# Optimization experiments

Hardware: AMD Instinct MI355X
Metric: run time of the kernel (lower is better)

Reference implementation:

```python
"""Hybrid decoder block (1 layer): macaron SwiGLU -> parallel [sliding-window GQA with sinks + T5 relative bias | HGRN2 gated linear recurrence] merged by per-channel sigmoid gates -> macaron SwiGLU -> gated per-layer input embedding -> final RMSNorm.

Inputs:  x (BATCH, SEQ, D_MODEL) float32, p (DEPTH, BATCH, SEQ, PLE_DIM) float32, plus parameters.
Output:  (BATCH, SEQ, D_MODEL).
All token mixing is causal (position t reads positions <= t).
"""
import jax, jax.numpy as jnp
from jax import lax
import numpy as np

D_MODEL = 1024
BATCH = 32
SEQ = 2048
DEPTH = 1

HEAD_DIM = 64
N_Q_HEADS = 8
N_KV_HEADS = 2
WINDOW = 128
ATT_BLOCK = 128
N_BUCKETS = 32
MAX_DISTANCE = 128
REC_HEADS = 4
REC_KEY_DIM = 128
REC_VAL_DIM = 128
REC_CHUNK = 64
D_FF = 2816
PLE_DIM = 256
EPS = 1e-6

ATT_Q_W = N_Q_HEADS * HEAD_DIM
ATT_KV_W = N_KV_HEADS * HEAD_DIM
REC_K_W = REC_HEADS * REC_KEY_DIM
REC_V_W = REC_HEADS * REC_VAL_DIM
IN_W = ATT_Q_W + 2 * ATT_KV_W + 2 * REC_K_W + 2 * REC_V_W + 2 * D_MODEL


def _split_points():
    widths = [ATT_Q_W, ATT_KV_W, ATT_KV_W, REC_K_W, REC_K_W, REC_V_W, REC_V_W, D_MODEL]
    return [int(v) for v in np.cumsum(widths)]


def rms_norm(x, g):
    xf = x.astype(jnp.float32)
    y = xf * lax.rsqrt(jnp.mean(xf * xf, axis=-1, keepdims=True) + EPS)
    return (y * g.astype(jnp.float32)).astype(x.dtype)


def swiglu(x, w_in, w_out):
    gate, up = jnp.split(x @ w_in, 2, axis=-1)
    return (jax.nn.silu(gate) * up) @ w_out


def t5_band_buckets():
    """Static causal T5 buckets and distances for the banded layout: query qi of block n
    against keys kj of blocks [n-1, n]; distance = (ATT_BLOCK + qi) - kj. Shapes [blk, 2*blk]."""
    qi = np.arange(ATT_BLOCK)[:, None] + ATT_BLOCK
    kj = np.arange(2 * ATT_BLOCK)[None, :]
    dist = qi - kj
    n = np.maximum(dist, 0)
    max_exact = N_BUCKETS // 2
    large = max_exact + (np.log(np.maximum(n, 1) / max_exact)
                         / np.log(MAX_DISTANCE / max_exact)
                         * (N_BUCKETS - max_exact)).astype(np.int32)
    large = np.minimum(large, N_BUCKETS - 1)
    bucket = np.where(n < max_exact, n, large).astype(np.int32)
    return bucket, dist.astype(np.int32)


def sliding_window_attention(q, k, v, rel_table, sinks):
    """q [B,S,Hq,dh], k/v [B,S,Hkv,dh], rel_table [N_BUCKETS,Hq], sinks [Hq] -> [B,S,Hq*dh]."""
    B, S = q.shape[0], q.shape[1]
    nb = S // ATT_BLOCK
    G = N_Q_HEADS // N_KV_HEADS
    qb = q.reshape(B, nb, ATT_BLOCK, N_KV_HEADS, G, HEAD_DIM)

    def band(t):
        t = t.reshape(B, nb, ATT_BLOCK, N_KV_HEADS, HEAD_DIM)
        prev = jnp.pad(t, ((0, 0), (1, 0), (0, 0), (0, 0), (0, 0)))[:, :-1]
        return jnp.concatenate([prev, t], axis=2)

    kb, vb = band(k), band(v)
    s = jnp.einsum('bnqhgd,bnkhd->bnhgqk', qb, kb).astype(jnp.float32) * (HEAD_DIM ** -0.5)
    bucket, dist = t5_band_buckets()
    bias = rel_table.astype(jnp.float32)[bucket]
    bias = bias.transpose(2, 0, 1).reshape(N_KV_HEADS, G, ATT_BLOCK, 2 * ATT_BLOCK)
    key_pos = (jnp.arange(nb)[:, None, None] * ATT_BLOCK - ATT_BLOCK
               + jnp.arange(2 * ATT_BLOCK)[None, None, :])
    dist_j = jnp.asarray(dist)[None]
    valid = (dist_j >= 0) & (dist_j < WINDOW) & (key_pos >= 0)
    s = jnp.where(valid[None, :, None, None], s + bias, -jnp.inf)
    sink = sinks.astype(jnp.float32).reshape(N_KV_HEADS, G, 1, 1)
    m = jnp.maximum(jnp.max(s, axis=-1, keepdims=True), sink)
    e = jnp.exp(s - m)
    probs = e / (jnp.sum(e, axis=-1, keepdims=True) + jnp.exp(sink - m))
    o = jnp.einsum('bnhgqk,bnkhd->bnqhgd', probs.astype(v.dtype), vb)
    return o.reshape(B, S, ATT_Q_W)


def hgrn2_recurrence(q, f_logit, i, lb):
    """HGRN2: f = lb + (1-lb)*sigmoid(f_logit); S_t = diag(f_t) S_{t-1} + (1-f_t) i_t^T; o_t = S_t^T q_t.
    q, f_logit [B,S,H,dk], i [B,S,H,dv], lb [H*dk]. Chunkwise over REC_CHUNK positions."""
    B, S = q.shape[0], q.shape[1]
    nc = S // REC_CHUNK
    lbf = lb.astype(jnp.float32).reshape(REC_HEADS, REC_KEY_DIM)
    f = lbf + (1.0 - lbf) * jax.nn.sigmoid(f_logit.astype(jnp.float32))
    log_f = jnp.log(f)
    k = 1.0 - f

    def to_chunks(t):
        return t.reshape(B, nc, REC_CHUNK, REC_HEADS, t.shape[-1]).transpose(1, 0, 3, 2, 4)

    qc = to_chunks(q.astype(jnp.float32))
    kc = to_chunks(k)
    vc = to_chunks(i.astype(jnp.float32))
    gc = to_chunks(log_f)
    causal = jnp.tril(jnp.ones((REC_CHUNK, REC_CHUNK), dtype=bool))[:, :, None]

    def step(state, inp):
        qt, kt, vt, gt = inp
        b = jnp.cumsum(gt, axis=2)
        diff = b[:, :, :, None, :] - b[:, :, None, :, :]
        decay = jnp.exp(jnp.where(causal, diff, -jnp.inf))
        attn = jnp.einsum('bhtd,bhsd,bhtsd->bhts', qt, kt, decay)
        o = (jnp.einsum('bhts,bhsv->bhtv', attn, vt)
             + jnp.einsum('bhtd,bhdv->bhtv', qt * jnp.exp(b), state))
        b_last = b[:, :, -1:, :]
        new_state = (jnp.exp(b_last[:, :, 0, :])[..., None] * state
                     + jnp.einsum('bhsd,bhsv->bhdv', kt * jnp.exp(b_last - b), vt))
        return new_state, o

    s0 = jnp.zeros((B, REC_HEADS, REC_KEY_DIM, REC_VAL_DIM), jnp.float32)
    _, o = lax.scan(step, s0, (qc, kc, vc, gc))
    return o.transpose(1, 0, 3, 2, 4).reshape(B, S, REC_HEADS, REC_VAL_DIM).astype(q.dtype)


def setup_inputs(seed: int = 0) -> dict:
    key = jax.random.key(seed)
    ks = jax.random.split(key, 24)
    f32 = jnp.float32

    def nrm(k, shape, scale):
        return jax.random.normal(k, shape, f32) * scale

    def gain(k, shape):
        return 1.0 + 0.05 * jax.random.normal(k, shape, f32)

    return {
        "x": nrm(ks[0], (BATCH, SEQ, D_MODEL), 1.0),
        "p": nrm(ks[1], (DEPTH, BATCH, SEQ, PLE_DIM), 1.0),
        "rel_bias": nrm(ks[2], (N_BUCKETS, N_Q_HEADS), 0.5),
        "lb_param": nrm(ks[3], (DEPTH + 1, REC_K_W), 1.0),
        "norm_ffn1": gain(ks[4], (DEPTH, D_MODEL)),
        "w_ffn1_in": nrm(ks[5], (DEPTH, D_MODEL, 2 * D_FF), D_MODEL ** -0.5),
        "w_ffn1_out": nrm(ks[6], (DEPTH, D_FF, D_MODEL), D_FF ** -0.5),
        "norm_mix": gain(ks[7], (DEPTH, D_MODEL)),
        "w_in": nrm(ks[8], (DEPTH, D_MODEL, IN_W), D_MODEL ** -0.5),
        "attn_sinks": nrm(ks[9], (DEPTH, N_Q_HEADS), 1.0),
        "rec_norm": gain(ks[10], (DEPTH, REC_VAL_DIM)),
        "w_att_proj": nrm(ks[11], (DEPTH, ATT_Q_W, D_MODEL), ATT_Q_W ** -0.5),
        "w_rec_proj": nrm(ks[12], (DEPTH, REC_V_W, D_MODEL), REC_V_W ** -0.5),
        "w_out": nrm(ks[13], (DEPTH, D_MODEL, D_MODEL), D_MODEL ** -0.5),
        "norm_ffn2": gain(ks[14], (DEPTH, D_MODEL)),
        "w_ffn2_in": nrm(ks[15], (DEPTH, D_MODEL, 2 * D_FF), D_MODEL ** -0.5),
        "w_ffn2_out": nrm(ks[16], (DEPTH, D_FF, D_MODEL), D_FF ** -0.5),
        "norm_ple": gain(ks[17], (DEPTH, D_MODEL)),
        "w_ple_gate": nrm(ks[18], (DEPTH, D_MODEL, D_MODEL), D_MODEL ** -0.5),
        "w_ple_proj": nrm(ks[19], (DEPTH, PLE_DIM, D_MODEL), PLE_DIM ** -0.5),
        "norm_final": gain(ks[20], (D_MODEL,)),
    }


def reference(x, p, rel_bias, lb_param, norm_ffn1, w_ffn1_in, w_ffn1_out, norm_mix, w_in,
              attn_sinks, rec_norm, w_att_proj, w_rec_proj, w_out, norm_ffn2, w_ffn2_in,
              w_ffn2_out, norm_ple, w_ple_gate, w_ple_proj, norm_final):
    B, S = x.shape[0], x.shape[1]
    lower_bounds = jnp.cumsum(jax.nn.softmax(lb_param.astype(jnp.float32), axis=0), axis=0)
    splits = _split_points()
    h = x
    for layer in range(DEPTH):
        h = h + 0.5 * swiglu(rms_norm(h, norm_ffn1[layer]), w_ffn1_in[layer], w_ffn1_out[layer])

        u = rms_norm(h, norm_mix[layer])
        proj = u @ w_in[layer]
        aq, ak, av, rq, rf, ri, rg, ga, gb = jnp.split(proj, splits, axis=-1)

        att = sliding_window_attention(
            aq.reshape(B, S, N_Q_HEADS, HEAD_DIM),
            ak.reshape(B, S, N_KV_HEADS, HEAD_DIM),
            av.reshape(B, S, N_KV_HEADS, HEAD_DIM),
            rel_bias, attn_sinks[layer])

        rec = hgrn2_recurrence(
            rq.reshape(B, S, REC_HEADS, REC_KEY_DIM),
            rf.reshape(B, S, REC_HEADS, REC_KEY_DIM),
            ri.reshape(B, S, REC_HEADS, REC_VAL_DIM),
            lower_bounds[layer])
        rec = rms_norm(rec, rec_norm[layer]).reshape(B, S, REC_V_W) * jax.nn.sigmoid(rg)

        y_a = att @ w_att_proj[layer]
        y_b = rec @ w_rec_proj[layer]
        merged = jax.nn.sigmoid(ga) * y_a + jax.nn.sigmoid(gb) * y_b
        h = h + merged @ w_out[layer]

        h = h + 0.5 * swiglu(rms_norm(h, norm_ffn2[layer]), w_ffn2_in[layer], w_ffn2_out[layer])

        gate = jax.nn.sigmoid(rms_norm(h, norm_ple[layer]) @ w_ple_gate[layer])
        h = h + gate * (p[layer] @ w_ple_proj[layer])
    return rms_norm(h, norm_final)
```

## Files before the change

kernel.hip:

```cpp
#include <hip/hip_runtime.h>
#include <hip/hip_cooperative_groups.h>
#include <cstdio>
#include <cstdint>
namespace cg = cooperative_groups;
namespace pg8 {
#define PG8_LAS __attribute__((address_space(3)))
typedef unsigned short bf16_t;
typedef short bf16x8 __attribute__((ext_vector_type(8)));
typedef float f32x4 __attribute__((ext_vector_type(4)));
typedef unsigned u32x4 __attribute__((ext_vector_type(4)));
constexpr int BM = 256, BK = 64, HALF = 128, HTB = HALF * BK * 2  , STAGE_BYTES = 8 * HTB, NXCD = 8, WGM = 8;

__host__ __device__ __forceinline__ int lds_byte(int r, int c) { const int st = (r >> 4) * 2 + (c >> 5), rr = r & 15, cc = c & 31, ob = rr * 64 + cc * 2; return st * 1024 + (ob ^ (((ob >> 9) & 1) << 5)); }
__host__ __device__ __forceinline__ void stage_rc(int b, int& R, int& C) { const int st = b / 1024, sb = b % 1024, swz = sb ^ (((sb >> 9) & 1) << 5); R = (st >> 1) * 16 + swz / 64; C = (st & 1) * 32 + (swz % 64) / 2; }
__host__ __device__ __forceinline__ int perm32(int rho) { const int n = rho >> 4, i = rho & 15; return 8 * (i >> 2) + 4 * n + (i & 3); }

struct Unit { int pm, pn; };
struct Gemm { const bf16_t* A; const bf16_t* Bt; int M, N, K; };

struct StaticOrder {
    int nM, nN, nwg, G, c;
    __host__ __device__ void init(int M, int N, int G_, int c_) { nM = M / BM; nN = N / BM; nwg = nM * nN; G = G_; c = c_; }
    __host__ __device__ bool next(int i, Unit& u) const {
        const long L = (long)i * G + c; if (L >= nwg) return false;
        int wgid = (int)L; { const int q = nwg / NXCD, r = nwg % NXCD, xcd = wgid % NXCD, off = wgid / NXCD; wgid = (xcd < r ? xcd * (q + 1) : r * (q + 1) + (xcd - r) * q) + off; }
        const int nig = WGM * nN, gid = wgid / nig, fm = gid * WGM, gsz = (nM - fm) < WGM ? (nM - fm) : WGM;
        u.pm = fm + ((wgid % nig) % gsz); u.pn = (wgid % nig) / gsz; return true;
    }
    __device__ __forceinline__ void a_ready(const Unit&) const {}
    __device__ __forceinline__ void done(const Unit&) const {}
};

__device__ __forceinline__ unsigned cvt_pk_bf16(float lo, float hi) { unsigned r; asm volatile("v_cvt_pk_bf16_f32 %0, %1, %2" : "=v"(r) : "v"(lo), "v"(hi)); return r; }
typedef float f32x2 __attribute__((ext_vector_type(2)));
__device__ __forceinline__ float sigm(float x) { return __builtin_amdgcn_rcpf(1.0f + __builtin_amdgcn_exp2f(-1.44269504f * x)); }
__device__ __forceinline__ float bflo(unsigned w) { return __uint_as_float(w << 16); }
__device__ __forceinline__ float bfhi(unsigned w) { return __uint_as_float(w & 0xffff0000u); }
constexpr float RMS_EPS = 1e-6f;

struct EpiSwiglu {
    static constexpr bool PERM = true, AFTER_DRAIN = false, ROWSTAT = true;
    bf16_t* O; const float* ss;
    __device__ __forceinline__ void operator()(const f32x4 (&acc)[2][2][4][2], const Unit& u, int wr, int wc, int fr, int fq, const PG8_LAS float* rs, PG8_LAS float* xch, int tid) const {
        const int row0 = u.pm * BM + wr * 64 + fr, col0 = u.pn * 128 + wc * 32 + 8 * fq;
        float rv[2][4];
#pragma unroll
        for (int ai = 0; ai < 2; ++ai)
#pragma unroll
            for (int m = 0; m < 4; ++m) { const f32x4 q4 = *(const PG8_LAS f32x4*)(rs + (ai * HALF + wr * 64 + m * 16 + fr) * 4); rv[ai][m] = (q4[0] + q4[1]) + (q4[2] + q4[3]); }
#pragma unroll
        for (int ai = 0; ai < 2; ++ai)
#pragma unroll
            for (int m = 0; m < 4; ++m) {
                const int row = row0 + ai * HALF + m * 16;
                const float rinv = __builtin_amdgcn_rsqf(rv[ai][m] * (1.0f / 1024.0f) + RMS_EPS);
                const float nrl = -1.44269504f * rinv, rsq2 = rinv * rinv;
                unsigned ww[4];
#pragma unroll
                for (int n = 0; n < 2; ++n) {
                    const f32x4 ag = acc[ai][0][m][n], au = acc[ai][1][m][n];
                    const f32x4 t = ag * nrl;
                    f32x4 e; e[0] = __builtin_amdgcn_exp2f(t[0]); e[1] = __builtin_amdgcn_exp2f(t[1]); e[2] = __builtin_amdgcn_exp2f(t[2]); e[3] = __builtin_amdgcn_exp2f(t[3]);
                    const f32x4 d = e + 1.0f;
                    f32x4 r; r[0] = __builtin_amdgcn_rcpf(d[0]); r[1] = __builtin_amdgcn_rcpf(d[1]); r[2] = __builtin_amdgcn_rcpf(d[2]); r[3] = __builtin_amdgcn_rcpf(d[3]);
                    const f32x4 a = (ag * au) * (r * rsq2);
                    ww[2 * n] = cvt_pk_bf16(a[0], a[1]); ww[2 * n + 1] = cvt_pk_bf16(a[2], a[3]);
                }
                u32x4 w; w.x = ww[0]; w.y = ww[1]; w.z = ww[2]; w.w = ww[3];
                *(u32x4*)(O + (size_t)row * 2816 + col0) = w;
            }
    }
};

#define UNPK8(V_, lo4, hi4) do { const u32x4 v__ = (V_); lo4 = (f32x4){bflo(v__.x), bfhi(v__.x), bflo(v__.y), bfhi(v__.y)}; hi4 = (f32x4){bflo(v__.z), bfhi(v__.z), bflo(v__.w), bfhi(v__.w)}; } while (0)
#define SUMSQ8(a, b) (((a)[0] * (a)[0] + (a)[1] * (a)[1]) + ((a)[2] * (a)[2] + (a)[3] * (a)[3]) + ((b)[0] * (b)[0] + (b)[1] * (b)[1]) + ((b)[2] * (b)[2] + (b)[3] * (b)[3]))
template <bool BASE_F32> struct EpiRes {
    static constexpr bool PERM = true, AFTER_DRAIN = false, ROWSTAT = false;
    const float* base; bf16_t* hb; float* ssout; float alpha;
    __device__ __forceinline__ void operator()(const f32x4 (&acc)[2][2][4][2], const Unit& u, int wr, int wc, int fr, int fq, const PG8_LAS float* rs, PG8_LAS float* xch, int tid) const {
        const int row0 = u.pm * BM + wr * 64 + fr, col0 = u.pn * BM + wc * 32 + 8 * fq;
        if constexpr (!BASE_F32) {
            u32x4 pw[2][4][2];
#pragma unroll
            for (int ai = 0; ai < 2; ++ai)
#pragma unroll
                for (int m = 0; m < 4; ++m)
#pragma unroll
                    for (int bj = 0; bj < 2; ++bj) pw[ai][m][bj] = *(const u32x4*)(hb + (size_t)(row0 + ai * HALF + m * 16) * 1024 + col0 + bj * HALF);
#pragma unroll
            for (int ai = 0; ai < 2; ++ai)
#pragma unroll
                for (int m = 0; m < 4; ++m) {
                    const int row = row0 + ai * HALF + m * 16; float s = 0.f;
#pragma unroll
                    for (int bj = 0; bj < 2; ++bj) {
                        const size_t off = (size_t)row * 1024 + col0 + bj * HALF;
                        f32x4 b0, b1; UNPK8(pw[ai][m][bj], b0, b1);
                        const f32x4 o0 = b0 + acc[ai][bj][m][0] * alpha, o1 = b1 + acc[ai][bj][m][1] * alpha;
                        u32x4 w; w.x = cvt_pk_bf16(o0[0], o0[1]); w.y = cvt_pk_bf16(o0[2], o0[3]); w.z = cvt_pk_bf16(o1[0], o1[1]); w.w = cvt_pk_bf16(o1[2], o1[3]);
                        *(u32x4*)(hb + off) = w;
                        s += SUMSQ8(o0, o1);
                    }
                    s += __shfl_xor(s, 16); s += __shfl_xor(s, 32);
                    if (fq == 0) xch[(row - u.pm * BM) * 4 + wc] = s;
                }
        } else {
            f32x4 pb[2][2][2][2];
#define ER_LOAD(slot, g) do { _Pragma("unroll") for (int mm = 0; mm < 2; ++mm) _Pragma("unroll") for (int bj = 0; bj < 2; ++bj) { \
                const size_t off_ = (size_t)(row0 + ((g) >> 1) * HALF + (2 * ((g) & 1) + mm) * 16) * 1024 + col0 + bj * HALF; \
                pb[slot][mm][bj][0] = __builtin_nontemporal_load((const f32x4*)(base + off_)); pb[slot][mm][bj][1] = __builtin_nontemporal_load((const f32x4*)(base + off_ + 4)); } } while (0)
            ER_LOAD(0, 0);
#pragma unroll
            for (int g = 0; g < 4; ++g) {
                if (g + 1 < 4) ER_LOAD((g + 1) & 1, g + 1);
#pragma unroll
                for (int mm = 0; mm < 2; ++mm) {
                    const int ai = g >> 1, m = 2 * (g & 1) + mm; const int row = row0 + ai * HALF + m * 16; float s = 0.f;
#pragma unroll
                    for (int bj = 0; bj < 2; ++bj) {
                        const size_t off = (size_t)row * 1024 + col0 + bj * HALF;
                        const f32x4 o0 = pb[g & 1][mm][bj][0] + acc[ai][bj][m][0] * alpha, o1 = pb[g & 1][mm][bj][1] + acc[ai][bj][m][1] * alpha;
                        u32x4 w; w.x = cvt_pk_bf16(o0[0], o0[1]); w.y = cvt_pk_bf16(o0[2], o0[3]); w.z = cvt_pk_bf16(o1[0], o1[1]); w.w = cvt_pk_bf16(o1[2], o1[3]);
                        *(u32x4*)(hb + off) = w;
                        s += SUMSQ8(o0, o1);
                    }
                    s += __shfl_xor(s, 16); s += __shfl_xor(s, 32);
                    if (fq == 0) xch[(row - u.pm * BM) * 4 + wc] = s;
                }
            }
#undef ER_LOAD
        }
        asm volatile("s_waitcnt lgkmcnt(0)\n\ts_barrier" ::: "memory");
        if (tid < BM) { const f32x4 q4 = *(const PG8_LAS f32x4*)(xch + tid * 4); ssout[((size_t)u.pm * BM + tid) * 4 + u.pn] = (q4[0] + q4[1]) + (q4[2] + q4[3]); }
    }
};

struct EpiWin {
    static constexpr bool PERM = true, AFTER_DRAIN = false, ROWSTAT = true;
    const float* ss; const float* lbp; bf16_t *Q, *Kb, *VT, *RQ, *RG, *RIT, *SG, *GA, *GB;
    __device__ __forceinline__ void operator()(const f32x4 (&acc)[2][2][4][2], const Unit& u, int wr, int wc, int fr, int fq, const PG8_LAS float* rs, PG8_LAS float* xch, int tid) const {
        const int pn = u.pn, row0 = u.pm * BM + wr * 64 + fr, cl = wc * 32 + 8 * fq;
        int kind = 0; float scale = 1.f; bf16_t* dst = Q; int pitch = 512, cbase = 0; int trw = 0;
        if (pn < 2) { dst = Q; cbase = pn * 256; scale = 0.125f; }
        else if (pn == 2) { dst = Kb; pitch = 128; cbase = 0; }
        else if (pn < 5) { dst = RQ; cbase = (pn - 3) * 256; }
        else if (pn < 7) { dst = RG; cbase = (pn - 5) * 256; kind = 1; }
        else if (pn < 9) { dst = RIT; cbase = (pn - 7) * 256; trw = 512; }
        else if (pn < 11) { dst = SG; cbase = (pn - 9) * 256; kind = 2; }
        else if (pn < 15) { dst = GA; pitch = 1024; cbase = (pn - 11) * 256; kind = 2; }
        else { dst = GB; pitch = 1024; cbase = (pn - 15) * 256; kind = 2; }
        f32x4 lb[2][2];
#pragma unroll
        for (int bj = 0; bj < 2; ++bj)
#pragma unroll
            for (int n = 0; n < 2; ++n) lb[bj][n] = (f32x4){0.f, 0.f, 0.f, 0.f};
        if (kind == 1) {
#pragma unroll
            for (int bj = 0; bj < 2; ++bj)
#pragma unroll
                for (int n = 0; n < 2; ++n) {
                    const int c = cbase + bj * HALF + cl + 4 * n;
                    const f32x4 p0 = *(const f32x4*)(lbp + c), p1 = *(const f32x4*)(lbp + 512 + c);
#pragma unroll
                    for (int j = 0; j < 4; ++j) lb[bj][n][j] = sigm(p0[j] - p1[j]);
                }
        }
        float rv[2][4];
#pragma unroll
        for (int ai = 0; ai < 2; ++ai)
#pragma unroll
            for (int m = 0; m < 4; ++m) { const f32x4 q4 = *(const PG8_LAS f32x4*)(rs + (ai * HALF + wr * 64 + m * 16 + fr) * 4); rv[ai][m] = (q4[0] + q4[1]) + (q4[2] + q4[3]); }
#pragma unroll
        for (int ai = 0; ai < 2; ++ai)
#pragma unroll
            for (int m = 0; m < 4; ++m) {
                const int row = row0 + ai * HALF + m * 16;
                const float rinv = __builtin_amdgcn_rsqf(rv[ai][m] * (1.0f / 1024.0f) + RMS_EPS);
#pragma unroll
                for (int bj = 0; bj < 2; ++bj) {
                    f32x4 v[2];
#pragma unroll
                    for (int n = 0; n < 2; ++n) {
                        v[n] = acc[ai][bj][m][n] * rinv;
                        if (kind == 0) v[n] = v[n] * scale;
                        else {
#pragma unroll
                            for (int j = 0; j < 4; ++j) v[n][j] = sigm(v[n][j]);
                            if (kind == 1) {
#pragma unroll
                                for (int j = 0; j < 4; ++j) v[n][j] = __builtin_amdgcn_logf(lb[bj][n][j] + (1.0f - lb[bj][n][j]) * v[n][j]) * 0.69314718056f;
                            }
                        }
                    }
                    const bool tr = (trw != 0) || (pn == 2 && bj == 1);
                    if (!tr) {
                        u32x4 w; w.x = cvt_pk_bf16(v[0][0], v[0][1]); w.y = cvt_pk_bf16(v[0][2], v[0][3]); w.z = cvt_pk_bf16(v[1][0], v[1][1]); w.w = cvt_pk_bf16(v[1][2], v[1][3]);
                        *(u32x4*)(dst + (size_t)row * pitch + cbase + bj * HALF + cl) = w;
                    } else {
                        bf16_t* tb = (pn == 2) ? VT : RIT; const int cw = (pn == 2) ? 128 : 512; const int c0 = (pn == 2) ? cl : cbase + bj * HALF + cl;
                        bf16_t* p = tb + (((size_t)((row >> 11) * cw + c0)) << 11) + (row & 2047);
#pragma unroll
                        for (int n = 0; n < 2; ++n)
#pragma unroll
                            for (int j = 0; j < 4; ++j) p[(size_t)(4 * n + j) << 11] = (bf16_t)(cvt_pk_bf16(v[n][j], v[n][j]) & 0xffffu);
                    }
                }
            }
    }
};

template <bool ADD> struct EpiGate {
    static constexpr bool PERM = true, AFTER_DRAIN = false, ROWSTAT = false;
    const bf16_t* gate; bf16_t* MG;
    __device__ __forceinline__ void operator()(const f32x4 (&acc)[2][2][4][2], const Unit& u, int wr, int wc, int fr, int fq, const PG8_LAS float* rs, PG8_LAS float* xch, int tid) const {
        const int row0 = u.pm * BM + wr * 64 + fr, col0 = u.pn * BM + wc * 32 + 8 * fq;
        u32x4 gwb[2][2][2], pwb[2][2][2];
#define EG_LOAD(slot, g) do { _Pragma("unroll") for (int mm = 0; mm < 2; ++mm) _Pragma("unroll") for (int bj = 0; bj < 2; ++bj) { \
            const size_t off_ = (size_t)(row0 + ((g) >> 1) * HALF + (2 * ((g) & 1) + mm) * 16) * 1024 + col0 + bj * HALF; \
            gwb[slot][mm][bj] = *(const u32x4*)(gate + off_); if (ADD) pwb[slot][mm][bj] = *(const u32x4*)(MG + off_); } } while (0)
        EG_LOAD(0, 0);
#pragma unroll
        for (int g = 0; g < 4; ++g) {
            if (g + 1 < 4) EG_LOAD((g + 1) & 1, g + 1);
#pragma unroll
            for (int mm = 0; mm < 2; ++mm) {
                const int ai = g >> 1, m = 2 * (g & 1) + mm; const int row = row0 + ai * HALF + m * 16;
#pragma unroll
                for (int bj = 0; bj < 2; ++bj) {
                    const size_t off = (size_t)row * 1024 + col0 + bj * HALF;
                    f32x4 g0, g1; UNPK8(gwb[g & 1][mm][bj], g0, g1);
                    f32x4 o0 = g0 * acc[ai][bj][m][0], o1 = g1 * acc[ai][bj][m][1];
                    if (ADD) { f32x4 p0, p1; UNPK8(pwb[g & 1][mm][bj], p0, p1); o0 += p0; o1 += p1; }
                    u32x4 w; w.x = cvt_pk_bf16(o0[0], o0[1]); w.y = cvt_pk_bf16(o0[2], o0[3]); w.z = cvt_pk_bf16(o1[0], o1[1]); w.w = cvt_pk_bf16(o1[2], o1[3]);
                    *(u32x4*)(MG + off) = w;
                }
            }
        }
#undef EG_LOAD
    }
};

struct EpiStoreBf16 {
    static constexpr bool PERM = true, AFTER_DRAIN = false, ROWSTAT = false;
    bf16_t* T;
    __device__ __forceinline__ void operator()(const f32x4 (&acc)[2][2][4][2], const Unit& u, int wr, int wc, int fr, int fq, const PG8_LAS float* rs, PG8_LAS float* xch, int tid) const {
        const int row0 = u.pm * BM + wr * 64 + fr, col0 = u.pn * BM + wc * 32 + 8 * fq;
#pragma unroll
        for (int ai = 0; ai < 2; ++ai)
#pragma unroll
            for (int m = 0; m < 4; ++m) {
                const int row = row0 + ai * HALF + m * 16;
#pragma unroll
                for (int bj = 0; bj < 2; ++bj) {
                    const size_t off = (size_t)row * 1024 + col0 + bj * HALF;
                    const f32x4 a0 = acc[ai][bj][m][0], a1 = acc[ai][bj][m][1];
                    u32x4 w; w.x = cvt_pk_bf16(a0[0], a0[1]); w.y = cvt_pk_bf16(a0[2], a0[3]); w.z = cvt_pk_bf16(a1[0], a1[1]); w.w = cvt_pk_bf16(a1[2], a1[3]);
                    *(u32x4*)(T + off) = w;
                }
            }
    }
};

struct EpiPle2 {
    static constexpr bool PERM = true, AFTER_DRAIN = false, ROWSTAT = true;
    const float* ss; const bf16_t* T; const bf16_t* h3b; bf16_t* h4b; float* ssout;
    __device__ __forceinline__ void operator()(const f32x4 (&acc)[2][2][4][2], const Unit& u, int wr, int wc, int fr, int fq, const PG8_LAS float* rs, PG8_LAS float* xch, int tid) const {
        const int row0 = u.pm * BM + wr * 64 + fr, col0 = u.pn * BM + wc * 32 + 8 * fq;
        float rv[2][4];
#pragma unroll
        for (int ai = 0; ai < 2; ++ai)
#pragma unroll
            for (int m = 0; m < 4; ++m) { const f32x4 q4 = *(const PG8_LAS f32x4*)(rs + (ai * HALF + wr * 64 + m * 16 + fr) * 4); rv[ai][m] = (q4[0] + q4[1]) + (q4[2] + q4[3]); }
        u32x4 hwb[2][2], twb[2][2];
#define EP_LOAD(slot, g) do { _Pragma("unroll") for (int bj = 0; bj < 2; ++bj) { \
            const size_t off_ = (size_t)(row0 + ((g) >> 2) * HALF + ((g) & 3) * 16) * 1024 + col0 + bj * HALF; \
            hwb[slot][bj] = *(const u32x4*)(h3b + off_); twb[slot][bj] = *(const u32x4*)(T + off_); } } while (0)
        EP_LOAD(0, 0);
#pragma unroll
        for (int g = 0; g < 8; ++g) {
            if (g + 1 < 8) EP_LOAD((g + 1) & 1, g + 1);
            {
                const int ai = g >> 2, m = g & 3; const int row = row0 + ai * HALF + m * 16; float s = 0.f;
                const float rinv = __builtin_amdgcn_rsqf(rv[ai][m] * (1.0f / 1024.0f) + RMS_EPS);
#pragma unroll
                for (int bj = 0; bj < 2; ++bj) {
                    const size_t off = (size_t)row * 1024 + col0 + bj * HALF;
                    f32x4 b0, b1, t0, t1; UNPK8(hwb[g & 1][bj], b0, b1); UNPK8(twb[g & 1][bj], t0, t1);
                    f32x4 o0, o1;
#pragma unroll
                    for (int j = 0; j < 4; ++j) { o0[j] = b0[j] + sigm(acc[ai][bj][m][0][j] * rinv) * t0[j]; o1[j] = b1[j] + sigm(acc[ai][bj][m][1][j] * rinv) * t1[j]; }
                    u32x4 w; w.x = cvt_pk_bf16(o0[0], o0[1]); w.y = cvt_pk_bf16(o0[2], o0[3]); w.z = cvt_pk_bf16(o1[0], o1[1]); w.w = cvt_pk_bf16(o1[2], o1[3]);
                    *(u32x4*)(h4b + off) = w;
                    s += SUMSQ8(o0, o1);
                }
                s += __shfl_xor(s, 16); s += __shfl_xor(s, 32);
                if (fq == 0) xch[(row - u.pm * BM) * 4 + wc] = s;
            }
        }
#undef EP_LOAD
        asm volatile("s_waitcnt lgkmcnt(0)\n\ts_barrier" ::: "memory");
        if (tid < BM) { const f32x4 q4 = *(const PG8_LAS f32x4*)(xch + tid * 4); ssout[((size_t)u.pm * BM + tid) * 4 + u.pn] = (q4[0] + q4[1]) + (q4[2] + q4[3]); }
    }
};

template <class Epi, class Sched, bool ALIGN_EPI = false, bool SP2 = false>
__device__ __forceinline__ void gemm_phase(PG8_LAS unsigned char* lds, const Gemm g, const Sched& S, const Epi& E) {
    int tid_ = threadIdx.x; asm volatile("" : "+v"(tid_));
    const int tid = tid_, wid = __builtin_amdgcn_readfirstlane(tid >> 6), lane = tid & 63, wr = wid >> 2, wc = wid & 3, fr = lane & 15, fq = lane >> 4;
    const int K = g.K, nt = K / BK;
    unsigned voffA[2], voffB[2];
#pragma unroll
    for (int i = 0; i < 2; ++i) { int R, C; stage_rc(tid * 16 + i * 8192, R, C); const int Rb = Epi::PERM ? ((R & ~31) + perm32(R & 31)) : R;
        voffA[i] = (unsigned)(R * K + C) * 2u; voffB[i] = (unsigned)(Rb * K + C) * 2u; }
    const size_t kstep = (size_t)(BK * 2);
    const size_t hstep = (size_t)HALF * K * 2;
    const size_t tstep = 2 * hstep;
    const unsigned ldsw = (unsigned)wid * 1024u;
    const int aoff = lds_byte(wr * 64 + fr, fq * 8), boff = lds_byte(wc * 32 + fr, fq * 8);
#define PG8_SA(b, h) (((b) * 2 + (h)) * HTB)
#define PG8_SB(b, h) ((4 + (b) * 2 + (h)) * HTB)
#define PG8_STAGE(bufoff, gbase, voff) do { _Pragma("unroll") for (int _i = 0; _i < 2; ++_i) \
        __builtin_amdgcn_global_load_lds((const unsigned*)((const char*)(gbase) + (voff)[_i]), (PG8_LAS unsigned*)(lds + (bufoff) + ldsw + _i * 8192), 16, 0, 0); } while (0)
#define PG8_LDA(dst, b, h) do { _Pragma("unroll") for (int m = 0; m < 4; ++m) _Pragma("unroll") for (int k = 0; k < 2; ++k) dst[m][k] = *(const PG8_LAS bf16x8*)(lds + PG8_SA(b, h) + aoff + m * 2048 + k * 1024); } while (0)
#define PG8_LDB(dst, b, h) do { _Pragma("unroll") for (int n = 0; n < 2; ++n) _Pragma("unroll") for (int k = 0; k < 2; ++k) dst[n][k] = *(const PG8_LAS bf16x8*)(lds + PG8_SB(b, h) + boff + n * 2048 + k * 1024); } while (0)
#define PG8_MMA(ai, bj, At, Bt) do { __builtin_amdgcn_s_setprio(1); _Pragma("unroll") for (int m = 0; m < 4; ++m) _Pragma("unroll") for (int n = 0; n < 2; ++n) _Pragma("unroll") for (int k = 0; k < 2; ++k) \
        acc[ai][bj][m][n] = __builtin_amdgcn_mfma_f32_16x16x32_bf16(Bt[n][k], At[m][k], acc[ai][bj][m][n], 0, 0, 0); __builtin_amdgcn_s_setprio(0); } while (0)
#define PG8_WAIT_V(n) asm volatile("s_waitcnt vmcnt(" #n ")" ::: "memory")
#define PG8_WAIT_L(n) asm volatile("s_waitcnt lgkmcnt(" #n ")" ::: "memory")
#define PG8_BAR __builtin_amdgcn_s_barrier()
#define PG8_SCHED __builtin_amdgcn_sched_barrier(0)
    Unit cur, nxt; int ui = 0;
    if (!S.next(0, cur)) return;
#define PG8_ROWSTAT_DMA(unit_, ui_) do { if constexpr (Epi::ROWSTAT) { if (wid < 4) { unsigned keep_; const float* gp_ = E.ss + ((size_t)(unit_).pm * BM + wid * 64 + lane) * 4; \
        const unsigned dst_ = (unsigned)__builtin_amdgcn_readfirstlane((int)((unsigned)(size_t)lds + 133120u + (unsigned)((ui_) & 1) * 4096u + (unsigned)wid * 1024u)); \
        asm volatile("s_mov_b32 %0, m0\n\ts_mov_b32 m0, %2\n\ts_nop 0\n\tglobal_load_lds_dwordx4 %1, off\n\ts_mov_b32 m0, %0" : "=&s"(keep_) : "v"(gp_), "s"(dst_) : "memory"); } } } while (0)
    PG8_ROWSTAT_DMA(cur, 0);
    f32x4 acc[2][2][4][2];
#pragma unroll
    for (int a = 0; a < 2; ++a)
#pragma unroll
        for (int b = 0; b < 2; ++b)
#pragma unroll
            for (int m = 0; m < 4; ++m)
#pragma unroll
                for (int n = 0; n < 2; ++n) acc[a][b][m][n] = (f32x4){0.f, 0.f, 0.f, 0.f};
    bf16x8 At[4][2], B0[2][2], B1[2][2];
    const char* cA = (const char*)g.A + (size_t)cur.pm * tstep; const char* cB = (const char*)g.Bt + (size_t)cur.pn * tstep;
    S.a_ready(cur);
    if constexpr (SP2) {
        PG8_STAGE(PG8_SB(0, 0), cB, voffB); PG8_STAGE(PG8_SB(0, 1), cB + hstep, voffB); PG8_STAGE(PG8_SA(0, 0), cA, voffA); PG8_STAGE(PG8_SA(0, 1), cA + hstep, voffA);
        if (wr == 1) PG8_BAR;
        PG8_WAIT_V(2); PG8_BAR;
        PG8_STAGE(PG8_SB(1, 0), cB + kstep, voffB); PG8_STAGE(PG8_SA(1, 0), cA + kstep, voffA); PG8_STAGE(PG8_SB(1, 1), cB + hstep + kstep, voffB);
        PG8_WAIT_V(6); PG8_BAR;
    } else {
        PG8_STAGE(PG8_SB(0, 0), cB, voffB); PG8_STAGE(PG8_SA(0, 0), cA, voffA); PG8_STAGE(PG8_SB(0, 1), cB + hstep, voffB); PG8_STAGE(PG8_SA(0, 1), cA + hstep, voffA);
        if (wr == 1) PG8_BAR;
        PG8_WAIT_V(4); PG8_BAR;
        PG8_STAGE(PG8_SB(1, 0), cB + kstep, voffB); PG8_STAGE(PG8_SA(1, 0), cA + kstep, voffA); PG8_STAGE(PG8_SB(1, 1), cB + hstep + kstep, voffB);
        PG8_WAIT_V(6); PG8_BAR;
    }
    for (;;) {
        const bool has_next = S.next(ui + 1, nxt);
        const char* nA = has_next ? (const char*)g.A + (size_t)nxt.pm * tstep : cA; const char* nB = has_next ? (const char*)g.Bt + (size_t)nxt.pn * tstep : cB;
        for (int t = 0; t < nt; t += 2) {
            const bool last = (t == nt - 2);
            const char* a1 = cA + (size_t)(t + 1) * kstep;
            const char* a2 = last ? nA : cA + (size_t)(t + 2) * kstep; const char* b2 = last ? nB : cB + (size_t)(t + 2) * kstep;
            const char* a3 = a2 + kstep; const char* b3 = b2 + kstep;
            if (last && has_next) S.a_ready(nxt);
            if constexpr (SP2) {
            PG8_LDB(B0, 0, 0); PG8_LDB(B1, 0, 1); PG8_SCHED; PG8_LDA(At, 0, 0); PG8_STAGE(PG8_SA(1, 1), a1 + hstep, voffA);
            PG8_WAIT_V(8); PG8_WAIT_L(0); PG8_BAR; PG8_MMA(0, 0, At, B0); PG8_MMA(0, 1, At, B1); PG8_BAR; PG8_SCHED;
            PG8_LDA(At, 0, 1); PG8_STAGE(PG8_SB(0, 0), b2, voffB); PG8_STAGE(PG8_SB(0, 1), b2 + hstep, voffB); PG8_STAGE(PG8_SA(0, 0), a2, voffA);
            PG8_WAIT_V(8); PG8_WAIT_L(0); PG8_BAR; PG8_MMA(1, 0, At, B0); PG8_MMA(1, 1, At, B1); PG8_BAR; PG8_SCHED;
            PG8_LDB(B0, 1, 0); PG8_LDB(B1, 1, 1); PG8_SCHED; PG8_LDA(At, 1, 0); PG8_STAGE(PG8_SA(0, 1), a2 + hstep, voffA);
            PG8_WAIT_V(8); PG8_WAIT_L(0); PG8_BAR; PG8_MMA(0, 0, At, B0); PG8_MMA(0, 1, At, B1); PG8_BAR; PG8_SCHED;
            PG8_LDA(At, 1, 1); PG8_STAGE(PG8_SB(1, 0), b3, voffB); PG8_STAGE(PG8_SB(1, 1), b3 + hstep, voffB); PG8_STAGE(PG8_SA(1, 0), a3, voffA);
            PG8_WAIT_V(8); PG8_WAIT_L(0); PG8_BAR; PG8_MMA(1, 0, At, B0); PG8_MMA(1, 1, At, B1); PG8_BAR; PG8_SCHED;
            } else {
            PG8_LDB(B0, 0, 0); PG8_SCHED; PG8_LDA(At, 0, 0); PG8_STAGE(PG8_SA(1, 1), a1 + hstep, voffA);
            PG8_WAIT_L(8); PG8_BAR; PG8_WAIT_L(0); PG8_MMA(0, 0, At, B0); PG8_BAR; PG8_SCHED;
            PG8_LDB(B1, 0, 1); PG8_STAGE(PG8_SB(0, 0), b2, voffB);
            PG8_BAR; PG8_WAIT_L(0); PG8_MMA(0, 1, At, B1); PG8_BAR;
            PG8_LDA(At, 0, 1); PG8_STAGE(PG8_SA(0, 0), a2, voffA);
            PG8_BAR; PG8_WAIT_L(0); PG8_MMA(1, 0, At, B0); PG8_BAR; PG8_SCHED;
            PG8_STAGE(PG8_SB(0, 1), b2 + hstep, voffB);
            PG8_WAIT_V(6); PG8_BAR; PG8_MMA(1, 1, At, B1); PG8_BAR;
            PG8_LDB(B0, 1, 0); PG8_SCHED; PG8_LDA(At, 1, 0); PG8_STAGE(PG8_SA(0, 1), a2 + hstep, voffA);
            PG8_WAIT_L(8); PG8_BAR; PG8_WAIT_L(0); PG8_MMA(0, 0, At, B0); PG8_BAR; PG8_SCHED;
            PG8_LDB(B1, 1, 1); PG8_STAGE(PG8_SB(1, 0), b3, voffB);
            PG8_BAR; PG8_WAIT_L(0); PG8_MMA(0, 1, At, B1); PG8_BAR;
            PG8_LDA(At, 1, 1); PG8_STAGE(PG8_SA(1, 0), a3, voffA);
            PG8_BAR; PG8_WAIT_L(0); PG8_MMA(1, 0, At, B0); PG8_BAR; PG8_SCHED;
            PG8_STAGE(PG8_SB(1, 1), b3 + hstep, voffB);
            PG8_WAIT_V(6); PG8_BAR; PG8_MMA(1, 1, At, B1); PG8_BAR;
            }
        }
        if constexpr (ALIGN_EPI) { if (wr == 0) PG8_BAR; }
        if constexpr (!Epi::AFTER_DRAIN) { int t2_ = threadIdx.x; asm volatile("" : "+v"(t2_)); const int l2_ = t2_ & 63, w2_ = __builtin_amdgcn_readfirstlane(t2_ >> 6);
            E(acc, cur, w2_ >> 2, w2_ & 3, l2_ & 15, l2_ >> 4, (const PG8_LAS float*)(lds + 133120 + (ui & 1) * 4096), (PG8_LAS float*)(lds + 141312), t2_); S.done(cur); }
        if (!has_next) break;
#pragma unroll
        for (int a = 0; a < 2; ++a)
#pragma unroll
            for (int b = 0; b < 2; ++b)
#pragma unroll
                for (int m = 0; m < 4; ++m)
#pragma unroll
                    for (int n = 0; n < 2; ++n) acc[a][b][m][n] = (f32x4){0.f, 0.f, 0.f, 0.f};
        cur = nxt; cA = nA; cB = nB; ++ui;
        if constexpr (ALIGN_EPI) { if (wr == 1) PG8_BAR; }
        PG8_ROWSTAT_DMA(cur, ui);
    }
    PG8_WAIT_V(0);
    if constexpr (!ALIGN_EPI) { if (wr == 0) PG8_BAR; }
    PG8_BAR;
    if constexpr (Epi::AFTER_DRAIN) { E.fused(acc, cur, wr, wc, fr, fq, lds, wid, lane); S.done(cur); }
#undef PG8_SA
#undef PG8_SB
#undef PG8_STAGE
#undef PG8_LDA
#undef PG8_LDB
#undef PG8_MMA
#undef PG8_WAIT_V
#undef PG8_WAIT_L
#undef PG8_BAR
#undef PG8_SCHED
#undef PG8_ROWSTAT_DMA
}
}

constexpr int MTOK = 65536, DM = 1024, DFF = 2816, SEQL = 2048, NBATCH = 32, INW = 4864, PLE = 256;
constexpr int STAGGER_US = 2;
constexpr int LDS_BYTES = 147456;
#define LAS __attribute__((address_space(3)))
typedef unsigned short bf16_t;
typedef float f32x4 __attribute__((ext_vector_type(4)));
typedef unsigned u32x4 __attribute__((ext_vector_type(4)));
typedef unsigned u32x2 __attribute__((ext_vector_type(2)));

constexpr size_t MiB = 1u << 20;
constexpr size_t WS_SS = 948 * MiB;
constexpr size_t WS_BAR = 1536 * 1024;
constexpr int MISC_OFF = 132096;
constexpr size_t WS_W1IN = 2 * MiB;
constexpr size_t WS_W1OUT = WS_W1IN + (size_t)5632 * 1024 * 2;
constexpr size_t WS_WIN = WS_W1OUT + (size_t)1024 * 2816 * 2;
constexpr size_t WS_WATT = WS_WIN + (size_t)4864 * 1024 * 2;
constexpr size_t WS_WREC = WS_WATT + (size_t)1024 * 512 * 2;
constexpr size_t WS_WOUT = WS_WREC + (size_t)1024 * 512 * 2;
constexpr size_t WS_W2IN = WS_WOUT + (size_t)1024 * 1024 * 2;
constexpr size_t WS_W2OUT = WS_W2IN + (size_t)5632 * 1024 * 2;
constexpr size_t WS_WG = WS_W2OUT + (size_t)1024 * 2816 * 2;
constexpr size_t WS_WP = WS_WG + (size_t)1024 * 1024 * 2;
constexpr size_t WS_WEND = WS_WP + (size_t)1024 * 256 * 2;
static_assert(WS_WEND <= 52 * MiB, "weights");
constexpr size_t WS_HB = 52 * MiB;
constexpr size_t WS_PB = WS_HB + 128 * MiB;
constexpr size_t WS_ATT = WS_PB + 32 * MiB;
constexpr size_t WS_REC = WS_ATT + 64 * MiB;
constexpr size_t WS_A = WS_REC + 64 * MiB;
constexpr size_t WS_Q = WS_A;
constexpr size_t WS_K = WS_Q + 64 * MiB;
constexpr size_t WS_VT = WS_K + 16 * MiB;
constexpr size_t WS_RQ = WS_VT + 16 * MiB;
constexpr size_t WS_RG = WS_RQ + 64 * MiB;
constexpr size_t WS_RIT = WS_RG + 64 * MiB;
constexpr size_t WS_SG = WS_RIT + 64 * MiB;
constexpr size_t WS_GA = WS_SG + 64 * MiB;
constexpr size_t WS_GB = WS_GA + 128 * MiB;
constexpr size_t WS_END = WS_GB + 128 * MiB;
constexpr size_t WS_ACT = WS_A;
constexpr size_t WS_MG = WS_A;
constexpr size_t WS_T = WS_A;
static_assert(WS_END <= 948 * MiB && WS_SS + (size_t)5 * MTOK * 16 <= 1024 * MiB, "d_ws map");

__device__ __forceinline__ float bf2f(unsigned short b) { return __uint_as_float((unsigned)b << 16); }
__device__ __forceinline__ float bflo(unsigned w) { return __uint_as_float(w << 16); }
__device__ __forceinline__ float bfhi(unsigned w) { return __uint_as_float(w & 0xffff0000u); }
__device__ __forceinline__ unsigned pk2(float lo, float hi) { return pg8::cvt_pk_bf16(lo, hi); }
#define LDS_WAIT() asm volatile("s_waitcnt lgkmcnt(0)" ::: "memory")

__constant__ unsigned char T5_BUCKET[128] = {0, 1, 2, 3, 4, 5, 6, 7, 8, 9, 10, 11, 12, 13, 14, 15, 16, 16, 16, 17, 17, 18, 18, 18, 19, 19, 19, 20, 20, 20, 20, 21, 21, 21, 21, 22, 22, 22, 22, 22, 23, 23, 23, 23, 23, 23, 24, 24, 24, 24, 24, 24, 25, 25, 25, 25, 25, 25, 25, 26, 26, 26, 26, 26, 26, 26, 26, 27, 27, 27, 27, 27, 27, 27, 27, 27, 27, 28, 28, 28, 28, 28, 28, 28, 28, 28, 28, 29, 29, 29, 29, 29, 29, 29, 29, 29, 29, 29, 29, 30, 30, 30, 30, 30, 30, 30, 30, 30, 30, 30, 30, 30, 30, 31, 31, 31, 31, 31, 31, 31, 31, 31, 31, 31, 31, 31, 31, 31};

__device__ __forceinline__ void p0_transpose_item(const float* W, int K, int N, bf16_t* WT, const float* gain, int swz, LAS float* scr, int item, int lane) {
    const int nblk = N / 32, kb = item / nblk, nb = item % nblk, k0 = 64 * kb, n0 = 32 * nb;
    int drow0 = n0;
    if (swz) { const int up = n0 >= DFF ? 1 : 0; const int j = n0 - up * DFF; drow0 = 256 * (j >> 7) + (j & 127) + 128 * up; }
#pragma unroll
    for (int i = 0; i < 32; ++i) { const int kk = 2 * i + (lane >> 5); const float g = gain ? gain[k0 + kk] : 1.0f; scr[kk * 33 + (lane & 31)] = __builtin_nontemporal_load(W + (size_t)(k0 + kk) * N + n0 + (lane & 31)) * g; }
    LDS_WAIT(); asm volatile("" ::: "memory");
    const int c = lane & 7;
#pragma unroll
    for (int j = 0; j < 4; ++j) { const int n = (lane >> 3) + 8 * j; const LAS float* s = scr + (8 * c) * 33 + n;
        u32x4 o; o.x = pk2(s[0 * 33], s[1 * 33]); o.y = pk2(s[2 * 33], s[3 * 33]); o.z = pk2(s[4 * 33], s[5 * 33]); o.w = pk2(s[6 * 33], s[7 * 33]);
        *(u32x4*)(WT + (size_t)(drow0 + n) * K + k0 + 8 * c) = o; }
    LDS_WAIT(); asm volatile("" ::: "memory");
}

struct Args { const float* in[21]; float* out; unsigned char* ws; };

__device__ __forceinline__ void p0_prologue(const Args& a, LAS unsigned char* lds, int tid, int lane, int wave, int G) {
    unsigned char* ws = a.ws;
    LAS float* scr = (LAS float*)(lds + wave * 16384);
    const int gw = blockIdx.x * 8 + wave, NGW = G * 8;
    constexpr int I1 = 16 * 176, I2 = 44 * 32, I3 = 16 * 152, I4 = 8 * 32, I6 = 16 * 32, I10 = 4 * 32;
    constexpr int NITEMS = I1 + I2 + I3 + I4 + I4 + I6 + I1 + I2 + I6 + I10;
    float* ss = (float*)(ws + WS_SS);
    bf16_t* HB = (bf16_t*)(ws + WS_HB);
    for (int pass = 0; pass < 2; ++pass) {
    if ((pass ^ (wave & 1)) == 0) {
    for (int it = gw; it < NITEMS; it += NGW) {
        int r = it;
        if (r < I1) { p0_transpose_item(a.in[5], 1024, 5632, (bf16_t*)(ws + WS_W1IN), a.in[4], 1, scr, r, lane); continue; } r -= I1;
        if (r < I2) { p0_transpose_item(a.in[6], 2816, 1024, (bf16_t*)(ws + WS_W1OUT), nullptr, 0, scr, r, lane); continue; } r -= I2;
        if (r < I3) { p0_transpose_item(a.in[8], 1024, 4864, (bf16_t*)(ws + WS_WIN), a.in[7], 0, scr, r, lane); continue; } r -= I3;
        if (r < I4) { p0_transpose_item(a.in[11], 512, 1024, (bf16_t*)(ws + WS_WATT), nullptr, 0, scr, r, lane); continue; } r -= I4;
        if (r < I4) { p0_transpose_item(a.in[12], 512, 1024, (bf16_t*)(ws + WS_WREC), nullptr, 0, scr, r, lane); continue; } r -= I4;
        if (r < I6) { p0_transpose_item(a.in[13], 1024, 1024, (bf16_t*)(ws + WS_WOUT), nullptr, 0, scr, r, lane); continue; } r -= I6;
        if (r < I1) { p0_transpose_item(a.in[15], 1024, 5632, (bf16_t*)(ws + WS_W2IN), a.in[14], 1, scr, r, lane); continue; } r -= I1;
        if (r < I2) { p0_transpose_item(a.in[16], 2816, 1024, (bf16_t*)(ws + WS_W2OUT), nullptr, 0, scr, r, lane); continue; } r -= I2;
        if (r < I6) { p0_transpose_item(a.in[18], 1024, 1024, (bf16_t*)(ws + WS_WG), a.in[17], 0, scr, r, lane); continue; } r -= I6;
        p0_transpose_item(a.in[19], 256, 1024, (bf16_t*)(ws + WS_WP), nullptr, 0, scr, r, lane);
    }
    } else {
    for (int m = gw; m < MTOK; m += 4 * NGW) {
        f32x4 v[4][4]; float s[4];
#pragma unroll
        for (int q = 0; q < 4; ++q) { const int mq = (m + q * NGW < MTOK) ? m + q * NGW : m; const f32x4* xr = (const f32x4*)(a.in[0] + (size_t)mq * DM) + lane;
#pragma unroll
            for (int j = 0; j < 4; ++j) v[q][j] = __builtin_nontemporal_load(xr + 64 * j); }
#pragma unroll
        for (int q = 0; q < 4; ++q) { s[q] = 0.f;
#pragma unroll
            for (int j = 0; j < 4; ++j) s[q] += (v[q][j].x * v[q][j].x + v[q][j].y * v[q][j].y) + (v[q][j].z * v[q][j].z + v[q][j].w * v[q][j].w); }
#pragma unroll
        for (int o = 1; o < 64; o <<= 1) {
#pragma unroll
            for (int q = 0; q < 4; ++q) s[q] += __shfl_xor(s[q], o); }
#pragma unroll
        for (int q = 0; q < 4; ++q) { const int mq = m + q * NGW;
            if (mq < MTOK) { u32x2* o8 = (u32x2*)(HB + (size_t)mq * DM) + lane;
#pragma unroll
                for (int j = 0; j < 4; ++j) { u32x2 w; w.x = pk2(v[q][j].x, v[q][j].y); w.y = pk2(v[q][j].z, v[q][j].w); o8[64 * j] = w; }
                if (lane == 0) *(f32x4*)(ss + (size_t)mq * 4) = (f32x4){s[q], 0.f, 0.f, 0.f}; } }
    }
    }
    }
    const int gt = blockIdx.x * 512 + tid, NGT = G * 512;
    bf16_t* PB = (bf16_t*)(ws + WS_PB);
    for (int i = gt; i < MTOK * PLE / 8; i += 4 * NGT) {
        f32x4 p0[4], p1[4];
#pragma unroll
        for (int q = 0; q < 4; ++q) { const int iq = (i + q * NGT < MTOK * PLE / 8) ? i + q * NGT : i; p0[q] = __builtin_nontemporal_load((const f32x4*)a.in[1] + 2 * iq); p1[q] = __builtin_nontemporal_load((const f32x4*)a.in[1] + 2 * iq + 1); }
#pragma unroll
        for (int q = 0; q < 4; ++q) { const int iq = i + q * NGT;
            if (iq < MTOK * PLE / 8) { u32x4 w; w.x = pk2(p0[q].x, p0[q].y); w.y = pk2(p0[q].z, p0[q].w); w.z = pk2(p1[q].x, p1[q].y); w.w = pk2(p1[q].z, p1[q].w); ((u32x4*)PB)[iq] = w; } }
    }
}


struct PartOrder {
    pg8::StaticOrder S; int pm0;
    __device__ void init(int Mpart, int N, int G, int c, int pm0_) { S.init(Mpart, N, G, c); pm0 = pm0_; }
    __device__ bool next(int i, pg8::Unit& u) const { const bool r = S.next(i, u); u.pm += pm0; return r; }
    __device__ __forceinline__ void a_ready(const pg8::Unit&) const {}
    __device__ __forceinline__ void done(const pg8::Unit&) const {}
};

struct RevOrder {
    pg8::StaticOrder S; int nr;
    __device__ void init(int M, int N, int G, int c) { S.init(M, N, G, c); nr = (S.nwg + G - 1) / G; }
    __device__ bool next(int i, pg8::Unit& u) const { if (i >= nr) return false; return S.next(nr - 1 - i, u); }
    __device__ __forceinline__ void a_ready(const pg8::Unit&) const {}
    __device__ __forceinline__ void done(const pg8::Unit&) const {}
};
#define XB_TMO      128
#define XB_XCNT(j)  (256  + 64 * (j))
#define XB_XSUB(j)  (1280 + 64 * (j))
#define XB_XGEN(j)  (2304 + 64 * (j))
#define XB_TOP      3328
#define XB_TOPGEN   3392
#define XCD_BAR_WORDS 3456
#define XB_SPIN_CAP (1u << 18)

__device__ __forceinline__ unsigned xb_ld(unsigned* p)              { return __hip_atomic_load(p, __ATOMIC_RELAXED, __HIP_MEMORY_SCOPE_AGENT); }
__device__ __forceinline__ unsigned xb_add(unsigned* p, unsigned v) { return __hip_atomic_fetch_add(p, v, __ATOMIC_RELAXED, __HIP_MEMORY_SCOPE_AGENT); }
__device__ __forceinline__ unsigned xb_xcc_id() { return (unsigned)__builtin_amdgcn_s_getreg((3 << 11) | 20) & 0xFu; }
#define XB_SPIN(cond, bar) do { unsigned _sp = 0; while (cond) { __builtin_amdgcn_s_sleep(1); \
    if ((++_sp & 255u) == 0u) { if (xb_ld(&(bar)[XB_TMO])) break; if (_sp > XB_SPIN_CAP) { atomicAdd(&(bar)[XB_TMO], 1u); break; } } } } while (0)

struct XcdBarrier {
    unsigned* bar; unsigned x;
    volatile LAS unsigned* st;
};

__device__ __forceinline__ XcdBarrier xcd_barrier_post(unsigned* bar, volatile LAS unsigned* st) {
    XcdBarrier b; b.bar = bar; b.x = xb_xcc_id(); b.st = st;
    if (threadIdx.x == 0) (void)xb_add(&bar[XB_XCNT(b.x)], 1u);
    return b;
}
__device__ __forceinline__ void xcd_barrier_complete(unsigned* bar, unsigned x, unsigned& nloc, unsigned& nx) {
    const unsigned G = gridDim.x * gridDim.y * gridDim.z;
    unsigned sum, cnt, mine, sp = 0u;
    for (;;) {
        sum = 0u; cnt = 0u; mine = 0u;
#pragma unroll
        for (unsigned j = 0; j < 16; ++j) { const unsigned c = xb_ld(&bar[XB_XCNT(j)]); sum += c; cnt += (c > 0u) ? 1u : 0u; mine = (j == x) ? c : mine; }
        if (sum == G) break;
        __builtin_amdgcn_s_sleep(1);
        if ((++sp & 255u) == 0u) { if (xb_ld(&bar[XB_TMO])) break; if (sp > XB_SPIN_CAP) { atomicAdd(&bar[XB_TMO], 1u); break; } }
    }
    nloc = mine > 0u ? mine : 1u; nx = cnt > 0u ? cnt : 1u;
}

__device__ __forceinline__ void xcd_barrier(const XcdBarrier& b) {
    asm volatile("s_waitcnt vmcnt(0)" ::: "memory");
    __syncthreads();
    if (threadIdx.x == 0) {
        unsigned* bar = b.bar;
        __builtin_amdgcn_s_waitcnt(0);
        unsigned nloc = b.st[0], nx = b.st[1];
        if (nloc == 0u) { xcd_barrier_complete(bar, b.x, nloc, nx); b.st[0] = nloc; b.st[1] = nx; }
        const unsigned old = xb_add(&bar[XB_XSUB(b.x)], 1u);
        const unsigned gen = old / nloc;
        if (old + 1u == (gen + 1u) * nloc) {
            __builtin_amdgcn_fence(__ATOMIC_RELEASE, "agent");
            asm volatile("s_waitcnt vmcnt(0)" ::: "memory");
            const unsigned og = xb_add(&bar[XB_TOP], 1u);
            const unsigned tg = og / nx;
            if (og + 1u == (tg + 1u) * nx) xb_add(&bar[XB_TOPGEN], 1u);
            else XB_SPIN(xb_ld(&bar[XB_TOPGEN]) == tg, bar);
            __builtin_amdgcn_fence(__ATOMIC_ACQUIRE, "agent");
            xb_add(&bar[XB_XGEN(b.x)], 1u);
            asm volatile("s_waitcnt vmcnt(0)" ::: "memory");
        } else {
            XB_SPIN(xb_ld(&bar[XB_XGEN(b.x)]) == gen, bar);
            __builtin_amdgcn_fence(__ATOMIC_ACQUIRE, "agent");
            asm volatile("s_waitcnt vmcnt(0)" ::: "memory");
        }
    }
    __syncthreads();
}

__device__ __forceinline__ void xcd_group_barrier(const XcdBarrier& b) {
    asm volatile("s_waitcnt vmcnt(0)" ::: "memory");
    __syncthreads();
    if (threadIdx.x == 0) {
        unsigned* bar = b.bar;
        __builtin_amdgcn_s_waitcnt(0);
        unsigned nloc = b.st[0], nx = b.st[1];
        if (nloc == 0u) { xcd_barrier_complete(bar, b.x, nloc, nx); b.st[0] = nloc; b.st[1] = nx; }
        const unsigned old = xb_add(&bar[XB_XSUB(b.x)], 1u);
        const unsigned gen = old / nloc;
        if (old + 1u == (gen + 1u) * nloc) xb_add(&bar[XB_XGEN(b.x)], 1u);
        else XB_SPIN(xb_ld(&bar[XB_XGEN(b.x)]) == gen, bar);
        __builtin_amdgcn_fence(__ATOMIC_ACQUIRE, "agent");
        asm volatile("s_waitcnt vmcnt(0)" ::: "memory");
    }
    __syncthreads();
}
typedef short bf16x8 __attribute__((ext_vector_type(8)));
typedef float f32x16 __attribute__((ext_vector_type(16)));
typedef float f32x2_t __attribute__((ext_vector_type(2)));
typedef __bf16 bf16x2_t __attribute__((ext_vector_type(2)));
__device__ __forceinline__ unsigned cvtpk_s(float lo, float hi) { f32x2_t v = {lo, hi}; bf16x2_t b = __builtin_convertvector(v, bf16x2_t); return __builtin_bit_cast(unsigned, b); }
__device__ __forceinline__ float ex(float x) { return __builtin_amdgcn_exp2f(x * 1.44269504f); }
#define LBAR() asm volatile("s_waitcnt lgkmcnt(0)\n\ts_barrier" ::: "memory")
#define MFMA32(a, b, c) __builtin_amdgcn_mfma_f32_32x32x16_bf16((a), (b), (c), 0, 0, 0)
__device__ __forceinline__ int crow(int r, int hi) { return (r & 3) + 8 * (r >> 2) + 4 * hi; }
__device__ __forceinline__ bf16x8 pack8(const f32x16& x, int s) {
    u32x4 p; p.x = cvtpk_s(x[8 * s], x[8 * s + 1]); p.y = cvtpk_s(x[8 * s + 2], x[8 * s + 3]); p.z = cvtpk_s(x[8 * s + 4], x[8 * s + 5]); p.w = cvtpk_s(x[8 * s + 6], x[8 * s + 7]);
    return __builtin_bit_cast(bf16x8, p);
}
__device__ __forceinline__ bf16x8 ld2x8(const LAS unsigned char* p) {
    const u32x2 lo = *(const LAS u32x2*)p, hi = *(const LAS u32x2*)(p + 16);
    u32x4 v; v.x = lo.x; v.y = lo.y; v.z = hi.x; v.w = hi.y; return __builtin_bit_cast(bf16x8, v);
}

__device__ __forceinline__ void attn_mfma_units(LAS unsigned char* lds, int u0, int ustride, int nunits, const bf16_t* Q, const bf16_t* Kb, const bf16_t* VT, const float* relb, const float* sinks, bf16_t* ATT, int tid) {
    constexpr int KP = 144, VP = 520;
    constexpr float LOG2E = 1.44269504f;
    LAS unsigned char* Ks = lds; LAS unsigned char* Vs = lds + 256 * KP; LAS float* ext = (LAS float*)(lds + 256 * KP + 64 * VP);
    const int lane = tid & 63, wv = tid >> 6, g = wv >> 1, l32 = lane & 31, hi = lane >> 5;
    const int skey = tid >> 1, shalf = tid & 1, sd = tid >> 3, sseg = tid & 7;
    u32x4 kw[4], vw[4];
#define AT_LOAD(u_) do { const int b_ = (u_) >> 5, n_ = ((u_) >> 1) & 15, hk_ = (u_) & 1; \
        const int kpos_ = n_ * 128 - 128 + skey, vpos_ = n_ * 128 - 128 + sseg * 32; \
        const u32x4* ks_ = (const u32x4*)(Kb + (size_t)(b_ * SEQL + (kpos_ < 0 ? 0 : kpos_)) * 128 + hk_ * 64 + shalf * 32); \
        const u32x4* vs_ = (const u32x4*)(VT + ((size_t)((b_ * 2 + hk_) * 64 + sd) << 11) + (vpos_ < 0 ? 0 : vpos_)); \
        _Pragma("unroll") for (int i = 0; i < 4; ++i) { kw[i] = ks_[i]; vw[i] = vs_[i]; } \
        if (kpos_ < 0) { _Pragma("unroll") for (int i = 0; i < 4; ++i) kw[i] = (u32x4){0u, 0u, 0u, 0u}; } \
        if (vpos_ < 0) { _Pragma("unroll") for (int i = 0; i < 4; ++i) vw[i] = (u32x4){0u, 0u, 0u, 0u}; } } while (0)
    if (u0 < nunits) AT_LOAD(u0);
    for (int unit = u0; unit < nunits; unit += ustride) {
        const int b = unit >> 5, n = (unit >> 1) & 15, hk = unit & 1, head = hk * 4 + g;
        {   LAS u32x4* d = (LAS u32x4*)(Ks + skey * KP + shalf * 64);
#pragma unroll
            for (int i = 0; i < 4; ++i) d[i] = kw[i];
            LAS u32x2* dd = (LAS u32x2*)(Vs + sd * VP + sseg * 64);
#pragma unroll
            for (int i = 0; i < 4; ++i) { u32x2 a; a.x = vw[i].x; a.y = vw[i].y; u32x2 c; c.x = vw[i].z; c.y = vw[i].w; dd[2 * i] = a; dd[2 * i + 1] = c; }
            for (int i = tid; i < 4 * 192; i += 512) { const int gg = i / 192, dist = i % 192 - 32;
                ext[i] = (dist >= 0 && dist < 128) ? relb[(int)T5_BUCKET[dist & 127] * 8 + hk * 4 + gg] * LOG2E : -INFINITY; }
        }
        bf16x8 qc[2][4];
#pragma unroll
        for (int sb = 0; sb < 2; ++sb) { const size_t row_ = (size_t)b * SEQL + n * 128 + 32 * (2 * (wv & 1) + sb) + l32;
#pragma unroll
            for (int ds = 0; ds < 4; ++ds) qc[sb][ds] = *(const bf16x8*)(Q + row_ * 512 + head * 64 + 16 * ds + 8 * hi); }
        LBAR();
        if (unit + ustride < nunits) AT_LOAD(unit + ustride);
        const float sink = sinks[head] * LOG2E;
        const LAS float* ex0 = ext + g * 192 + l32 - 4 * hi;
#pragma unroll
        for (int sb = 0; sb < 2; ++sb) {
            const int a = 2 * (wv & 1) + sb;
            const size_t row = (size_t)b * SEQL + n * 128 + 32 * a + l32;
            f32x16 S[5];
            {   bf16x8 kfr[2][4];
#pragma unroll
                for (int ds = 0; ds < 4; ++ds) kfr[0][ds] = *(const LAS bf16x8*)(Ks + (32 * a + l32) * KP + (16 * ds + 8 * hi) * 2);
#pragma unroll
                for (int t = 0; t < 5; ++t) {
                    if (t + 1 < 5) {
#pragma unroll
                        for (int ds = 0; ds < 4; ++ds) kfr[(t + 1) & 1][ds] = *(const LAS bf16x8*)(Ks + (32 * (a + t + 1) + l32) * KP + (16 * ds + 8 * hi) * 2);
                    }
                    f32x16 acc;
#pragma unroll
                    for (int r = 0; r < 16; ++r) acc[r] = 0.f;
#pragma unroll
                    for (int ds = 0; ds < 4; ++ds) acc = MFMA32(kfr[t & 1][ds], qc[sb][ds], acc);
                    S[t] = acc;
                }
            }
            float mx = sink;
#pragma unroll
            for (int t = 0; t < 5; ++t) {
                const bool dead = (n == 0) && (a + t < 4);
#pragma unroll
                for (int r = 0; r < 16; ++r) {
                    float sv = __builtin_fmaf(S[t][r], LOG2E, ex0[160 - 32 * t - (r & 3) - 8 * (r >> 2)]);
                    sv = dead ? -INFINITY : sv;
                    S[t][r] = sv; mx = fmaxf(mx, sv);
                }
            }
            mx = fmaxf(mx, __shfl_xor(mx, 32));
            float l = 0.f;
#pragma unroll
            for (int t = 0; t < 5; ++t)
#pragma unroll
                for (int r = 0; r < 16; ++r) { const float p = __builtin_amdgcn_exp2f(S[t][r] - mx); S[t][r] = p; l += p; }
            l += __shfl_xor(l, 32); l += __builtin_amdgcn_exp2f(sink - mx);
            f32x16 O[2];
#pragma unroll
            for (int dt = 0; dt < 2; ++dt)
#pragma unroll
                for (int r = 0; r < 16; ++r) O[dt][r] = 0.f;
            {   bf16x8 vfr[2][4];
#pragma unroll
                for (int i = 0; i < 4; ++i) vfr[0][i] = ld2x8(Vs + (l32 + 32 * (i & 1)) * VP + (32 * a + 16 * (i >> 1) + 4 * hi) * 2);
#pragma unroll
                for (int t = 0; t < 5; ++t) {
                    if (t + 1 < 5) {
#pragma unroll
                        for (int i = 0; i < 4; ++i) vfr[(t + 1) & 1][i] = ld2x8(Vs + (l32 + 32 * (i & 1)) * VP + (32 * (a + t + 1) + 16 * (i >> 1) + 4 * hi) * 2);
                    }
#pragma unroll
                    for (int kb = 0; kb < 2; ++kb) {
                        const bf16x8 pf = pack8(S[t], kb);
#pragma unroll
                        for (int dt = 0; dt < 2; ++dt) O[dt] = MFMA32(vfr[t & 1][2 * kb + dt], pf, O[dt]);
                    }
                }
            }
            const float rl = 1.0f / l;
#pragma unroll
            for (int dt = 0; dt < 2; ++dt)
#pragma unroll
                for (int c4 = 0; c4 < 4; ++c4) {
                    u32x2 w; w.x = cvtpk_s(O[dt][4 * c4] * rl, O[dt][4 * c4 + 1] * rl); w.y = cvtpk_s(O[dt][4 * c4 + 2] * rl, O[dt][4 * c4 + 3] * rl);
                    *(u32x2*)(ATT + row * 512 + head * 64 + 32 * dt + 8 * c4 + 4 * hi) = w;
                }
            asm volatile("" ::: "memory");
        }
        LBAR();
    }
#undef AT_LOAD
}

__device__ __forceinline__ void rec_mfma_unit(LAS unsigned char* lds, int unit, const bf16_t* RQ, const bf16_t* RG, const bf16_t* RIT, const bf16_t* SG, const float* recnorm, bf16_t* REC, int tid) {
    constexpr int PQ = 272, PK = 144;
    LAS unsigned char* QT = lds;
    LAS unsigned char* KT = lds + 17408;
    LAS unsigned char* KH = lds + 34816;
    LAS unsigned char* VS = lds + 53248;
    LAS unsigned char* ST = lds + 71680;
    LAS float* GM = (LAS float*)(lds + 106496);
    LAS float* SEG = (LAS float*)(lds + 107008);
    LAS float* PSS = (LAS float*)(lds + 111104);
    LAS float* GN = (LAS float*)(lds + 129536);
    LAS unsigned char* OT = lds + 112128;
    const int b = unit >> 2, h = unit & 3;
    const int lane = tid & 63, wv = tid >> 6, l32 = lane & 31, hi = lane >> 5;
    const size_t R0 = (size_t)b * SEQL;
    const int cp = lane, tseg = wv;
    const bf16_t* gsrc = RG + (R0 + 8 * tseg) * 512 + h * 128 + 2 * cp;
    const bf16_t* qsrc = RQ + (R0 + 8 * tseg) * 512 + h * 128 + 2 * cp;
    const int vdv = tid >> 2, vpart = tid & 3;
    const bf16_t* vsrc = RIT + (((size_t)((b * 4 + h) * 128 + vdv)) << 11) + vpart * 16;
    const int dvi = wv >> 1, tj = ((wv >> 2) ^ wv) & 1;
    const int di = wv >> 1, dj0 = 2 * (wv & 1);
    const int trow = 32 * tj + l32;
    const int wt = tid >> 3, wp = tid & 7;
    const size_t woff = (R0 + wt) * 512 + h * 128 + wp * 16;
    f32x16 SA[2];
#pragma unroll
    for (int x = 0; x < 2; ++x)
#pragma unroll
        for (int r = 0; r < 16; ++r) SA[x][r] = 0.f;
    if (tid < 128) GN[tid] = recnorm[tid];
    unsigned gw[8], qw[8]; u32x4 vw[2]; u32x4 sgw[2];
    sgw[0] = (u32x4){0u, 0u, 0u, 0u}; sgw[1] = sgw[0];
#pragma unroll
    for (int tt = 0; tt < 8; ++tt) { gw[tt] = *(const unsigned*)(gsrc + tt * 512); qw[tt] = *(const unsigned*)(qsrc + tt * 512); }
    vw[0] = *(const u32x4*)(vsrc); vw[1] = *(const u32x4*)(vsrc + 8);
#define REC_WRITEOUT(cc) do { const LAS u32x4* op_ = (const LAS u32x4*)(OT + wt * PQ + wp * 32); \
        _Pragma("unroll") for (int i_ = 0; i_ < 2; ++i_) { const u32x4 ov_ = op_[i_]; f32x4 a0_, a1_, s0_, s1_; \
            a0_ = (f32x4){bflo(ov_.x), bfhi(ov_.x), bflo(ov_.y), bfhi(ov_.y)}; a1_ = (f32x4){bflo(ov_.z), bfhi(ov_.z), bflo(ov_.w), bfhi(ov_.w)}; \
            s0_ = (f32x4){bflo(sgw[i_].x), bfhi(sgw[i_].x), bflo(sgw[i_].y), bfhi(sgw[i_].y)}; s1_ = (f32x4){bflo(sgw[i_].z), bfhi(sgw[i_].z), bflo(sgw[i_].w), bfhi(sgw[i_].w)}; \
            a0_ = a0_ * s0_; a1_ = a1_ * s1_; u32x4 w_; w_.x = cvtpk_s(a0_[0], a0_[1]); w_.y = cvtpk_s(a0_[2], a0_[3]); w_.z = cvtpk_s(a1_[0], a1_[1]); w_.w = cvtpk_s(a1_[2], a1_[3]); \
            *(u32x4*)(REC + woff + (size_t)(cc) * 64 * 512 + 8 * i_) = w_; } } while (0)
    for (int c = 0; c < 32; ++c) {
        f32x2_t fv[8], cpv[8]; f32x2_t run = {1.f, 1.f};
#pragma unroll
        for (int tt = 0; tt < 8; ++tt) { fv[tt].x = ex(bflo(gw[tt])); fv[tt].y = ex(bfhi(gw[tt])); run = run * fv[tt]; cpv[tt] = run; }
        *(LAS f32x2_t*)(SEG + tseg * 128 + 2 * cp) = run;
        LBAR();
        if (c > 0) REC_WRITEOUT(c - 1);
        f32x2_t pre = {1.f, 1.f}, tot = {1.f, 1.f};
#pragma unroll
        for (int s = 0; s < 8; ++s) { const f32x2_t v = *(const LAS f32x2_t*)(SEG + s * 128 + 2 * cp); tot = tot * v; if (s < tseg) pre = pre * v; }
        f32x2_t kh[8];
#pragma unroll
        for (int tt = 0; tt < 8; ++tt) {
            const f32x2_t E = pre * cpv[tt];
            f32x2_t rE; rE.x = fminf(__builtin_amdgcn_rcpf(E.x), 5.5e34f); rE.y = fminf(__builtin_amdgcn_rcpf(E.y), 5.5e34f);
            const f32x2_t k = 1.0f - fv[tt];
            f32x2_t qv; qv.x = bflo(qw[tt]); qv.y = bfhi(qw[tt]);
            const f32x2_t qt = qv * E, kt = k * rE;
            kh[tt] = k * (tot * rE);
            *(LAS unsigned*)(QT + (8 * tseg + tt) * PQ + 4 * cp) = cvtpk_s(qt.x, qt.y);
            *(LAS unsigned*)(KT + (8 * tseg + tt) * PQ + 4 * cp) = cvtpk_s(kt.x, kt.y);
        }
        { u32x4 w0, w1; w0.x = cvtpk_s(kh[0].x, kh[1].x); w0.y = cvtpk_s(kh[2].x, kh[3].x); w0.z = cvtpk_s(kh[4].x, kh[5].x); w0.w = cvtpk_s(kh[6].x, kh[7].x);
          w1.x = cvtpk_s(kh[0].y, kh[1].y); w1.y = cvtpk_s(kh[2].y, kh[3].y); w1.z = cvtpk_s(kh[4].y, kh[5].y); w1.w = cvtpk_s(kh[6].y, kh[7].y);
          *(LAS u32x4*)(KH + (2 * cp) * PK + 16 * tseg) = w0; *(LAS u32x4*)(KH + (2 * cp + 1) * PK + 16 * tseg) = w1; }
        if (tseg == 0) *(LAS f32x2_t*)(GM + 2 * cp) = tot;
        *(LAS u32x4*)(VS + vdv * PK + vpart * 32) = vw[0]; *(LAS u32x4*)(VS + vdv * PK + vpart * 32 + 16) = vw[1];
        LBAR();
        if (c + 1 < 32) {
            const size_t adv = (size_t)(c + 1) * 64;
#pragma unroll
            for (int tt = 0; tt < 8; ++tt) { gw[tt] = *(const unsigned*)(gsrc + (adv + tt) * 512); qw[tt] = *(const unsigned*)(qsrc + (adv + tt) * 512); }
            vw[0] = *(const u32x4*)(vsrc + adv); vw[1] = *(const u32x4*)(vsrc + adv + 8);
        }
        sgw[0] = *(const u32x4*)(SG + woff + (size_t)c * 64 * 512); sgw[1] = *(const u32x4*)(SG + woff + (size_t)c * 64 * 512 + 8);
        bf16x8 qf[8], kf[8];
#pragma unroll
        for (int ks = 0; ks < 8; ++ks) qf[ks] = *(const LAS bf16x8*)(QT + trow * PQ + (16 * ks + 8 * hi) * 2);
#pragma unroll
        for (int ks = 0; ks < 8; ++ks) kf[ks] = *(const LAS bf16x8*)(KT + l32 * PQ + (16 * ks + 8 * hi) * 2);
        bf16x8 vf[2];
#pragma unroll
        for (int kb = 0; kb < 2; ++kb) vf[kb] = ld2x8(VS + (32 * dvi + l32) * PK + (16 * kb + 4 * hi) * 2);
        f32x16 at0, at1;
#pragma unroll
        for (int r = 0; r < 16; ++r) { at0[r] = 0.f; at1[r] = 0.f; }
#pragma unroll
        for (int ks = 0; ks < 8; ++ks) at0 = MFMA32(kf[ks], qf[ks], at0);
        if (tj) {
#pragma unroll
            for (int ks = 0; ks < 8; ++ks) kf[ks] = *(const LAS bf16x8*)(KT + (32 + l32) * PQ + (16 * ks + 8 * hi) * 2);
#pragma unroll
            for (int ks = 0; ks < 8; ++ks) at1 = MFMA32(kf[ks], qf[ks], at1);
#pragma unroll
            for (int r = 0; r < 16; ++r) at1[r] = (crow(r, hi) <= l32) ? at1[r] : 0.f;
        } else {
#pragma unroll
            for (int r = 0; r < 16; ++r) at0[r] = (crow(r, hi) <= l32) ? at0[r] : 0.f;
        }
        if (c > 0) {
#pragma unroll
            for (int ks = 0; ks < 8; ++ks) kf[ks] = *(const LAS bf16x8*)(ST + (32 * dvi + l32) * PQ + (16 * ks + 8 * hi) * 2);
        }
        f32x16 oacc;
#pragma unroll
        for (int r = 0; r < 16; ++r) oacc[r] = 0.f;
#pragma unroll
        for (int kb = 0; kb < 2; ++kb) { const bf16x8 pf = pack8(at0, kb); oacc = MFMA32(vf[kb], pf, oacc); }
        if (tj) {
            bf16x8 vg[2];
#pragma unroll
            for (int kb = 0; kb < 2; ++kb) vg[kb] = ld2x8(VS + (32 * dvi + l32) * PK + (32 + 16 * kb + 4 * hi) * 2);
#pragma unroll
            for (int kb = 0; kb < 2; ++kb) { const bf16x8 pf = pack8(at1, kb); oacc = MFMA32(vg[kb], pf, oacc); }
        }
        if (c > 0) {
#pragma unroll
            for (int ks = 0; ks < 8; ++ks) oacc = MFMA32(kf[ks], qf[ks], oacc);
        }
        { float ps = 0.f;
#pragma unroll
          for (int r = 0; r < 16; ++r) ps += oacc[r] * oacc[r];
          ps += __shfl_xor(ps, 32);
          if (hi == 0) PSS[dvi * 64 + trow] = ps; }
        LBAR();
        {   const float tot2 = (PSS[trow] + PSS[64 + trow]) + (PSS[128 + trow] + PSS[192 + trow]);
            const float rinv = __builtin_amdgcn_rsqf(tot2 * (1.0f / 128.0f) + 1e-6f);
#pragma unroll
            for (int c4 = 0; c4 < 4; ++c4) {
                const f32x4 gnv = *(const LAS f32x4*)(GN + 32 * dvi + 8 * c4 + 4 * hi);
                u32x2 w; w.x = cvtpk_s(oacc[4 * c4] * rinv * gnv[0], oacc[4 * c4 + 1] * rinv * gnv[1]); w.y = cvtpk_s(oacc[4 * c4 + 2] * rinv * gnv[2], oacc[4 * c4 + 3] * rinv * gnv[3]);
                *(LAS u32x2*)(OT + trow * PQ + (32 * dvi + 8 * c4 + 4 * hi) * 2) = w;
            }
        }
#pragma unroll
        for (int c4 = 0; c4 < 4; ++c4) { const f32x4 gm = *(const LAS f32x4*)(GM + 32 * di + 8 * c4 + 4 * hi);
#pragma unroll
            for (int x = 0; x < 2; ++x)
#pragma unroll
                for (int j = 0; j < 4; ++j) SA[x][4 * c4 + j] *= gm[j]; }
        { bf16x8 af[4], bv[2][4];
#pragma unroll
          for (int ks = 0; ks < 4; ++ks) { af[ks] = *(const LAS bf16x8*)(KH + (32 * di + l32) * PK + (16 * ks + 8 * hi) * 2);
#pragma unroll
              for (int x = 0; x < 2; ++x) bv[x][ks] = *(const LAS bf16x8*)(VS + (32 * (dj0 + x) + l32) * PK + (16 * ks + 8 * hi) * 2); }
#pragma unroll
          for (int ks = 0; ks < 4; ++ks)
#pragma unroll
              for (int x = 0; x < 2; ++x) SA[x] = MFMA32(af[ks], bv[x][ks], SA[x]); }
#pragma unroll
        for (int x = 0; x < 2; ++x)
#pragma unroll
            for (int c4 = 0; c4 < 4; ++c4) { u32x2 w; w.x = cvtpk_s(SA[x][4 * c4], SA[x][4 * c4 + 1]); w.y = cvtpk_s(SA[x][4 * c4 + 2], SA[x][4 * c4 + 3]);
                *(LAS u32x2*)(ST + (32 * (dj0 + x) + l32) * PQ + (32 * di + 8 * c4 + 4 * hi) * 2) = w; }
    }
    LBAR();
    REC_WRITEOUT(31);
    LBAR();
#undef REC_WRITEOUT
}

#define ATTN_UNIT attn_mfma_unit
#define REC_UNIT rec_mfma_unit
__global__ void __launch_bounds__(512, 2) fwd_megakernel(Args a) {
    extern __shared__ __attribute__((aligned(16))) unsigned char lds_raw[];
    LAS unsigned char* lds = (LAS unsigned char*)lds_raw;
    cg::grid_group grid = cg::this_grid();
    const int G = gridDim.x, bx = blockIdx.x;
#define FRESH_TID() int tid_ = threadIdx.x; asm volatile("" : "+v"(tid_)); const int tid = tid_, lane = tid & 63, wave = __builtin_amdgcn_readfirstlane(tid >> 6); (void)lane; (void)wave
    unsigned char* ws = a.ws;
    float* ss0 = (float*)(ws + WS_SS); float* ss1 = ss0 + 4 * MTOK; float* ss2 = ss1 + 4 * MTOK; float* ss3 = ss2 + 4 * MTOK; float* ss4 = ss3 + 4 * MTOK;
    bf16_t* HB = (bf16_t*)(ws + WS_HB); bf16_t* PB = (bf16_t*)(ws + WS_PB); bf16_t* ATT = (bf16_t*)(ws + WS_ATT); bf16_t* REC = (bf16_t*)(ws + WS_REC);
    bf16_t* ACT = (bf16_t*)(ws + WS_ACT); bf16_t* MG = (bf16_t*)(ws + WS_MG); bf16_t* TPB = (bf16_t*)a.out;     bf16_t* H4B = (bf16_t*)(ws + WS_ATT);
    bf16_t* Qb = (bf16_t*)(ws + WS_Q); bf16_t* Kb = (bf16_t*)(ws + WS_K); bf16_t* VT = (bf16_t*)(ws + WS_VT); bf16_t* RQ = (bf16_t*)(ws + WS_RQ); bf16_t* RG = (bf16_t*)(ws + WS_RG);
    bf16_t* RIT = (bf16_t*)(ws + WS_RIT); bf16_t* SG = (bf16_t*)(ws + WS_SG); bf16_t* GA = (bf16_t*)(ws + WS_GA); bf16_t* GB = (bf16_t*)(ws + WS_GB);
    float* out = a.out;
    using pg8::Gemm; using pg8::StaticOrder; using pg8::gemm_phase;
    volatile LAS unsigned* MISC = (volatile LAS unsigned*)(lds + MISC_OFF);
    if (threadIdx.x < 32) MISC[threadIdx.x] = 0u;
    __syncthreads();
    const XcdBarrier xbar = xcd_barrier_post((unsigned*)(ws + WS_BAR), MISC + 8);

    { FRESH_TID(); p0_prologue(a, lds, tid, lane, wave, G); }
    grid.sync();

    { Gemm g{HB, (const bf16_t*)(ws + WS_W1IN), MTOK, 2 * DFF, DM}; StaticOrder S; S.init(MTOK, 2 * DFF, G, bx); pg8::EpiSwiglu E{ACT, ss0};
      gemm_phase<pg8::EpiSwiglu, StaticOrder, true, true>(lds, g, S, E); }
    xcd_barrier(xbar);
    { Gemm g{ACT, (const bf16_t*)(ws + WS_W1OUT), MTOK, DM, DFF}; StaticOrder S; S.init(MTOK, DM, G, bx); pg8::EpiRes<true> E{a.in[0], HB, ss1, 0.5f};
      gemm_phase<pg8::EpiRes<true>, StaticOrder, true, true>(lds, g, S, E); }
    xcd_barrier(xbar);
    { Gemm g{HB, (const bf16_t*)(ws + WS_WIN), MTOK, INW, DM}; StaticOrder S; S.init(MTOK, INW, G, bx); pg8::EpiWin E{ss1, a.in[3], Qb, Kb, VT, RQ, RG, RIT, SG, GA, GB};
      gemm_phase<pg8::EpiWin, StaticOrder, true, true>(lds, g, S, E); }
    xcd_barrier(xbar);
    {
        const int nrec = (G >= 256) ? 128 : G / 2;
        if (bx < nrec) { FRESH_TID(); for (int u = bx; u < NBATCH * 4; u += nrec) REC_UNIT(lds, u, RQ, RG, RIT, SG, a.in[10], REC, tid); }
        if (bx >= nrec) {
            const int na = G - nrec;
            { FRESH_TID();
            attn_mfma_units(lds, bx - nrec, na, NBATCH * 16 * 2, Qb, Kb, VT, a.in[2], a.in[9], ATT, tid); }
            Gemm g{PB, (const bf16_t*)(ws + WS_WP), MTOK, DM, PLE}; StaticOrder S; S.init(MTOK, DM, na, bx - nrec); pg8::EpiStoreBf16 E{TPB};
            gemm_phase<pg8::EpiStoreBf16, StaticOrder, true, true>(lds, g, S, E);
        }
    }
    xcd_barrier(xbar);
    { Gemm g{ATT, (const bf16_t*)(ws + WS_WATT), MTOK, DM, 512}; StaticOrder S; S.init(MTOK, DM, G, bx); pg8::EpiGate<false> E{GA, MG};
      gemm_phase<pg8::EpiGate<false>, StaticOrder, true, true>(lds, g, S, E); }
    { Gemm g{REC, (const bf16_t*)(ws + WS_WREC), MTOK, DM, 512}; StaticOrder S; S.init(MTOK, DM, G, bx); pg8::EpiGate<true> E{GB, MG};
      gemm_phase<pg8::EpiGate<true>, StaticOrder, true, true>(lds, g, S, E); }
    xcd_barrier(xbar);
    { Gemm g{MG, (const bf16_t*)(ws + WS_WOUT), MTOK, DM, DM}; StaticOrder S; S.init(MTOK, DM, G, bx); pg8::EpiRes<false> E{nullptr, HB, ss2, 1.0f};
      gemm_phase<pg8::EpiRes<false>, StaticOrder, true, true>(lds, g, S, E); }
    xcd_barrier(xbar);
    { Gemm g{HB, (const bf16_t*)(ws + WS_W2IN), MTOK, 2 * DFF, DM}; StaticOrder S; S.init(MTOK, 2 * DFF, G, bx); pg8::EpiSwiglu E{ACT, ss2};
      gemm_phase<pg8::EpiSwiglu, StaticOrder, true, true>(lds, g, S, E); }
    xcd_barrier(xbar);
    { Gemm g{ACT, (const bf16_t*)(ws + WS_W2OUT), MTOK, DM, DFF}; StaticOrder S; S.init(MTOK, DM, G, bx); pg8::EpiRes<false> E{nullptr, HB, ss3, 0.5f};
      gemm_phase<pg8::EpiRes<false>, StaticOrder, true, true>(lds, g, S, E); }
    xcd_barrier(xbar);
    { Gemm g{HB, (const bf16_t*)(ws + WS_WG), MTOK, DM, DM}; StaticOrder S; S.init(MTOK, DM, G, bx); pg8::EpiPle2 E{ss3, TPB, HB, H4B, ss4};
      gemm_phase<pg8::EpiPle2, StaticOrder, true, true>(lds, g, S, E); }
    xcd_barrier(xbar);
    {
        FRESH_TID();
        const int gw = bx * 8 + wave, NGW = G * 8;
        const f32x4* gf = (const f32x4*)a.in[20] + lane;
        f32x4 gv[4];
#pragma unroll
        for (int j = 0; j < 4; ++j) gv[j] = gf[64 * j];
        for (int m = gw; m < MTOK; m += 4 * NGW) {
            u32x2 w[4][4]; float rin[4];
#pragma unroll
            for (int q = 0; q < 4; ++q) { const int mq = (m + q * NGW < MTOK) ? m + q * NGW : m; const u32x2* hr = (const u32x2*)(H4B + (size_t)mq * DM) + lane;
                { const f32x4 q4 = *(const f32x4*)(ss4 + (size_t)mq * 4); rin[q] = (q4[0] + q4[1]) + (q4[2] + q4[3]); }
#pragma unroll
                for (int j = 0; j < 4; ++j) w[q][j] = __builtin_nontemporal_load(hr + 64 * j); }
#pragma unroll
            for (int q = 0; q < 4; ++q) { const int mq = m + q * NGW;
                if (mq < MTOK) { const float rinv = __builtin_amdgcn_rsqf(rin[q] * (1.0f / 1024.0f) + 1e-6f); f32x4* xr = (f32x4*)(out + (size_t)mq * DM) + lane;
#pragma unroll
                    for (int j = 0; j < 4; ++j) { f32x4 v = (f32x4){bflo(w[q][j].x), bfhi(w[q][j].x), bflo(w[q][j].y), bfhi(w[q][j].y)}; v = v * rinv * gv[j]; __builtin_nontemporal_store(v, xr + 64 * j); } } }
        }
    }
}

extern "C" void kernel_launch(void* const* d_in, const int* in_sizes, int n_in, void* d_out, int out_size, void* d_ws, size_t ws_size, hipStream_t stream) {
    static int grid = 0;
    if (grid == 0) {
        int dev = 0, cus = 0, per_cu = 0;
        (void)hipGetDevice(&dev);
        (void)hipDeviceGetAttribute(&cus, hipDeviceAttributeMultiprocessorCount, dev);
        (void)hipFuncSetAttribute((const void*)fwd_megakernel, hipFuncAttributeMaxDynamicSharedMemorySize, LDS_BYTES);
        if (hipOccupancyMaxActiveBlocksPerMultiprocessor(&per_cu, (const void*)fwd_megakernel, 512, LDS_BYTES) != hipSuccess || per_cu < 1) per_cu = 1;
        (void)hipGetLastError();
        if (cus <= 0) cus = 256;
        grid = cus * per_cu;
    }
    (void)hipMemsetAsync((unsigned char*)d_ws + WS_BAR, 0, XCD_BAR_WORDS * 4, stream);
    Args a{};
    for (int i = 0; i < 21; ++i) a.in[i] = (const float*)d_in[i];
    a.out = (float*)d_out; a.ws = (unsigned char*)d_ws;
    void* args[] = {&a};
    hipError_t e = hipLaunchCooperativeKernel((const void*)fwd_megakernel, dim3(grid), dim3(512), args, LDS_BYTES, stream);
    if (e != hipSuccess) fprintf(stderr, "cooperative launch failed: %s (grid %d)\n", hipGetErrorString(e), grid);
}
```

Measured before the change: 3.576 ms.

## Fuse attention and recurrence output projections into one K=1024 GEMM with mid-K gate rescale

Attention and recurrence outputs are written side by side into one [M,1024] buffer, and their projection weights are concatenated along K. The two separate K=512 GEMMs, with a read-modify-write of MG between them, become a single GEMM. The two sigmoid gates become ratio σ(ga)/σ(gb) and σ(gb), interleaved per tile by the input projection epilogue. The accumulator is multiplied by the ratio halfway through K and by σ(gb) at the end, which removes one GEMM pass and the MG reload. The cost is extra gate loads in the K-loop and possible numerical issues from the ratio, which is clamped at 3e38.

Measured after the change: 3.546 ms. About the same (-0.8%).

```diff
diff --git a/kernel.hip b/kernel.hip
--- a/kernel.hip
+++ b/kernel.hip
@@ -39,7 +39,7 @@
 constexpr float RMS_EPS = 1e-6f;
 
 struct EpiSwiglu {
-    static constexpr bool PERM = true, AFTER_DRAIN = false, ROWSTAT = true;
+    static constexpr bool PERM = true, AFTER_DRAIN = false, MIDK = false, ROWSTAT = true;
     bf16_t* O; const float* ss;
     __device__ __forceinline__ void operator()(const f32x4 (&acc)[2][2][4][2], const Unit& u, int wr, int wc, int fr, int fq, const PG8_LAS float* rs, PG8_LAS float* xch, int tid) const {
         const int row0 = u.pm * BM + wr * 64 + fr, col0 = u.pn * 128 + wc * 32 + 8 * fq;
@@ -75,7 +75,7 @@
 #define UNPK8(V_, lo4, hi4) do { const u32x4 v__ = (V_); lo4 = (f32x4){bflo(v__.x), bfhi(v__.x), bflo(v__.y), bfhi(v__.y)}; hi4 = (f32x4){bflo(v__.z), bfhi(v__.z), bflo(v__.w), bfhi(v__.w)}; } while (0)
 #define SUMSQ8(a, b) (((a)[0] * (a)[0] + (a)[1] * (a)[1]) + ((a)[2] * (a)[2] + (a)[3] * (a)[3]) + ((b)[0] * (b)[0] + (b)[1] * (b)[1]) + ((b)[2] * (b)[2] + (b)[3] * (b)[3]))
 template <bool BASE_F32> struct EpiRes {
-    static constexpr bool PERM = true, AFTER_DRAIN = false, ROWSTAT = false;
+    static constexpr bool PERM = true, AFTER_DRAIN = false, MIDK = false, ROWSTAT = false;
     const float* base; bf16_t* hb; float* ssout; float alpha;
     __device__ __forceinline__ void operator()(const f32x4 (&acc)[2][2][4][2], const Unit& u, int wr, int wc, int fr, int fq, const PG8_LAS float* rs, PG8_LAS float* xch, int tid) const {
         const int row0 = u.pm * BM + wr * 64 + fr, col0 = u.pn * BM + wc * 32 + 8 * fq;
@@ -136,7 +136,7 @@
 };
 
 struct EpiWin {
-    static constexpr bool PERM = true, AFTER_DRAIN = false, ROWSTAT = true;
+    static constexpr bool PERM = true, AFTER_DRAIN = false, MIDK = false, ROWSTAT = true;
     const float* ss; const float* lbp; bf16_t *Q, *Kb, *VT, *RQ, *RG, *RIT, *SG, *GA, *GB;
     __device__ __forceinline__ void operator()(const f32x4 (&acc)[2][2][4][2], const Unit& u, int wr, int wc, int fr, int fq, const PG8_LAS float* rs, PG8_LAS float* xch, int tid) const {
         const int pn = u.pn, row0 = u.pm * BM + wr * 64 + fr, cl = wc * 32 + 8 * fq;
@@ -147,8 +147,7 @@
         else if (pn < 7) { dst = RG; cbase = (pn - 5) * 256; kind = 1; }
         else if (pn < 9) { dst = RIT; cbase = (pn - 7) * 256; trw = 512; }
         else if (pn < 11) { dst = SG; cbase = (pn - 9) * 256; kind = 2; }
-        else if (pn < 15) { dst = GA; pitch = 1024; cbase = (pn - 11) * 256; kind = 2; }
-        else { dst = GB; pitch = 1024; cbase = (pn - 15) * 256; kind = 2; }
+        else { dst = GA; pitch = 1024; cbase = (pn - 11) * 128; kind = 3; }
         f32x4 lb[2][2];
 #pragma unroll
         for (int bj = 0; bj < 2; ++bj)
@@ -170,6 +169,28 @@
         for (int ai = 0; ai < 2; ++ai)
 #pragma unroll
             for (int m = 0; m < 4; ++m) { const f32x4 q4 = *(const PG8_LAS f32x4*)(rs + (ai * HALF + wr * 64 + m * 16 + fr) * 4); rv[ai][m] = (q4[0] + q4[1]) + (q4[2] + q4[3]); }
+        if (kind == 3) {
+#pragma unroll
+            for (int ai = 0; ai < 2; ++ai)
+#pragma unroll
+                for (int m = 0; m < 4; ++m) {
+                    const int row = row0 + ai * HALF + m * 16;
+                    const float nrl = -1.44269504f * __builtin_amdgcn_rsqf(rv[ai][m] * (1.0f / 1024.0f) + RMS_EPS);
+                    f32x4 rt[2], sb[2];
+#pragma unroll
+                    for (int n = 0; n < 2; ++n) {
+                        const f32x4 ta = acc[ai][0][m][n] * nrl, tb = acc[ai][1][m][n] * nrl;
+#pragma unroll
+                        for (int j = 0; j < 4; ++j) { const float da = 1.0f + __builtin_amdgcn_exp2f(ta[j]), db = 1.0f + __builtin_amdgcn_exp2f(tb[j]); const float rb = __builtin_amdgcn_rcpf(db);
+                            sb[n][j] = rb; rt[n][j] = fminf(db * __builtin_amdgcn_rcpf(da), 3.0e38f); }
+                    }
+                    u32x4 w; w.x = cvt_pk_bf16(rt[0][0], rt[0][1]); w.y = cvt_pk_bf16(rt[0][2], rt[0][3]); w.z = cvt_pk_bf16(rt[1][0], rt[1][1]); w.w = cvt_pk_bf16(rt[1][2], rt[1][3]);
+                    *(u32x4*)(GA + (size_t)row * 1024 + cbase + cl) = w;
+                    w.x = cvt_pk_bf16(sb[0][0], sb[0][1]); w.y = cvt_pk_bf16(sb[0][2], sb[0][3]); w.z = cvt_pk_bf16(sb[1][0], sb[1][1]); w.w = cvt_pk_bf16(sb[1][2], sb[1][3]);
+                    *(u32x4*)(GB + (size_t)row * 1024 + cbase + cl) = w;
+                }
+            return;
+        }
 #pragma unroll
         for (int ai = 0; ai < 2; ++ai)
 #pragma unroll
@@ -210,7 +231,7 @@
 };
 
 template <bool ADD> struct EpiGate {
-    static constexpr bool PERM = true, AFTER_DRAIN = false, ROWSTAT = false;
+    static constexpr bool PERM = true, AFTER_DRAIN = false, MIDK = false, ROWSTAT = false;
     const bf16_t* gate; bf16_t* MG;
     __device__ __forceinline__ void operator()(const f32x4 (&acc)[2][2][4][2], const Unit& u, int wr, int wc, int fr, int fq, const PG8_LAS float* rs, PG8_LAS float* xch, int tid) const {
         const int row0 = u.pm * BM + wr * 64 + fr, col0 = u.pn * BM + wc * 32 + 8 * fq;
@@ -241,7 +262,7 @@
 };
 
 struct EpiStoreBf16 {
-    static constexpr bool PERM = true, AFTER_DRAIN = false, ROWSTAT = false;
+    static constexpr bool PERM = true, AFTER_DRAIN = false, MIDK = false, ROWSTAT = false;
     bf16_t* T;
     __device__ __forceinline__ void operator()(const f32x4 (&acc)[2][2][4][2], const Unit& u, int wr, int wc, int fr, int fq, const PG8_LAS float* rs, PG8_LAS float* xch, int tid) const {
         const int row0 = u.pm * BM + wr * 64 + fr, col0 = u.pn * BM + wc * 32 + 8 * fq;
@@ -262,7 +283,7 @@
 };
 
 struct EpiPle2 {
-    static constexpr bool PERM = true, AFTER_DRAIN = false, ROWSTAT = true;
+    static constexpr bool PERM = true, AFTER_DRAIN = false, MIDK = false, ROWSTAT = true;
     const float* ss; const bf16_t* T; const bf16_t* h3b; bf16_t* h4b; float* ssout;
     __device__ __forceinline__ void operator()(const f32x4 (&acc)[2][2][4][2], const Unit& u, int wr, int wc, int fr, int fq, const PG8_LAS float* rs, PG8_LAS float* xch, int tid) const {
         const int row0 = u.pm * BM + wr * 64 + fr, col0 = u.pn * BM + wc * 32 + 8 * fq;
@@ -300,6 +321,48 @@
 #undef EP_LOAD
         asm volatile("s_waitcnt lgkmcnt(0)\n\ts_barrier" ::: "memory");
         if (tid < BM) { const f32x4 q4 = *(const PG8_LAS f32x4*)(xch + tid * 4); ssout[((size_t)u.pm * BM + tid) * 4 + u.pn] = (q4[0] + q4[1]) + (q4[2] + q4[3]); }
+    }
+};
+
+
+struct EpiMerge {
+    static constexpr bool PERM = true, AFTER_DRAIN = false, MIDK = true, ROWSTAT = false;
+    const bf16_t* RT; const bf16_t* SB; bf16_t* MG;
+    __device__ __forceinline__ void mid(f32x4 (&acc)[2][2][4][2], const Unit& u, int wr, int wc, int fr, int fq) const {
+        const int row0 = u.pm * BM + wr * 64 + fr, col0 = u.pn * BM + wc * 32 + 8 * fq;
+#pragma unroll
+        for (int ai = 0; ai < 2; ++ai) {
+            u32x4 gw[4][2];
+#pragma unroll
+            for (int m = 0; m < 4; ++m)
+#pragma unroll
+                for (int bj = 0; bj < 2; ++bj) gw[m][bj] = *(const u32x4*)(RT + (size_t)(row0 + ai * HALF + m * 16) * 1024 + col0 + bj * HALF);
+#pragma unroll
+            for (int m = 0; m < 4; ++m)
+#pragma unroll
+                for (int bj = 0; bj < 2; ++bj) { f32x4 g0, g1; UNPK8(gw[m][bj], g0, g1); acc[ai][bj][m][0] = acc[ai][bj][m][0] * g0; acc[ai][bj][m][1] = acc[ai][bj][m][1] * g1; }
+        }
+    }
+    __device__ __forceinline__ void operator()(const f32x4 (&acc)[2][2][4][2], const Unit& u, int wr, int wc, int fr, int fq, const PG8_LAS float* rs, PG8_LAS float* xch, int tid) const {
+        const int row0 = u.pm * BM + wr * 64 + fr, col0 = u.pn * BM + wc * 32 + 8 * fq;
+        u32x4 gw[2][4][2];
+#pragma unroll
+        for (int ai = 0; ai < 2; ++ai)
+#pragma unroll
+            for (int m = 0; m < 4; ++m)
+#pragma unroll
+                for (int bj = 0; bj < 2; ++bj) gw[ai][m][bj] = *(const u32x4*)(SB + (size_t)(row0 + ai * HALF + m * 16) * 1024 + col0 + bj * HALF);
+#pragma unroll
+        for (int ai = 0; ai < 2; ++ai)
+#pragma unroll
+            for (int m = 0; m < 4; ++m)
+#pragma unroll
+                for (int bj = 0; bj < 2; ++bj) {
+                    f32x4 g0, g1; UNPK8(gw[ai][m][bj], g0, g1);
+                    const f32x4 o0 = g0 * acc[ai][bj][m][0], o1 = g1 * acc[ai][bj][m][1];
+                    u32x4 w; w.x = cvt_pk_bf16(o0[0], o0[1]); w.y = cvt_pk_bf16(o0[2], o0[3]); w.z = cvt_pk_bf16(o1[0], o1[1]); w.w = cvt_pk_bf16(o1[2], o1[3]);
+                    *(u32x4*)(MG + (size_t)(row0 + ai * HALF + m * 16) * 1024 + col0 + bj * HALF) = w;
+                }
     }
 };
 
@@ -365,6 +428,8 @@
         const char* nA = has_next ? (const char*)g.A + (size_t)nxt.pm * tstep : cA; const char* nB = has_next ? (const char*)g.Bt + (size_t)nxt.pn * tstep : cB;
         for (int t = 0; t < nt; t += 2) {
             const bool last = (t == nt - 2);
+            if constexpr (Epi::MIDK) { if (t == nt / 2) { int t3_ = threadIdx.x; asm volatile("" : "+v"(t3_)); const int l3_ = t3_ & 63, w3_ = __builtin_amdgcn_readfirstlane(t3_ >> 6);
+                E.mid(acc, cur, w3_ >> 2, w3_ & 3, l3_ & 15, l3_ >> 4); } }
             const char* a1 = cA + (size_t)(t + 1) * kstep;
             const char* a2 = last ? nA : cA + (size_t)(t + 2) * kstep; const char* b2 = last ? nB : cB + (size_t)(t + 2) * kstep;
             const char* a3 = a2 + kstep; const char* b3 = b2 + kstep;
@@ -484,10 +549,12 @@
 
 __constant__ unsigned char T5_BUCKET[128] = {0, 1, 2, 3, 4, 5, 6, 7, 8, 9, 10, 11, 12, 13, 14, 15, 16, 16, 16, 17, 17, 18, 18, 18, 19, 19, 19, 20, 20, 20, 20, 21, 21, 21, 21, 22, 22, 22, 22, 22, 23, 23, 23, 23, 23, 23, 24, 24, 24, 24, 24, 24, 25, 25, 25, 25, 25, 25, 25, 26, 26, 26, 26, 26, 26, 26, 26, 27, 27, 27, 27, 27, 27, 27, 27, 27, 27, 28, 28, 28, 28, 28, 28, 28, 28, 28, 28, 29, 29, 29, 29, 29, 29, 29, 29, 29, 29, 29, 29, 30, 30, 30, 30, 30, 30, 30, 30, 30, 30, 30, 30, 30, 30, 31, 31, 31, 31, 31, 31, 31, 31, 31, 31, 31, 31, 31, 31, 31};
 
-__device__ __forceinline__ void p0_transpose_item(const float* W, int K, int N, bf16_t* WT, const float* gain, int swz, LAS float* scr, int item, int lane) {
+__device__ __forceinline__ void p0_transpose_item(const float* W, int K, int N, bf16_t* WT, const float* gain, int swz, LAS float* scr, int item, int lane, int ldk = 0, int koff = 0) {
+    if (ldk == 0) ldk = K;
     const int nblk = N / 32, kb = item / nblk, nb = item % nblk, k0 = 64 * kb, n0 = 32 * nb;
     int drow0 = n0;
-    if (swz) { const int up = n0 >= DFF ? 1 : 0; const int j = n0 - up * DFF; drow0 = 256 * (j >> 7) + (j & 127) + 128 * up; }
+    if (swz == 1) { const int up = n0 >= DFF ? 1 : 0; const int j = n0 - up * DFF; drow0 = 256 * (j >> 7) + (j & 127) + 128 * up; }
+    if (swz == 2 && n0 >= 2816) { const int up = n0 >= 3840 ? 1 : 0; const int j = n0 - 2816 - up * 1024; drow0 = 2816 + 256 * (j >> 7) + (j & 127) + 128 * up; }
 #pragma unroll
     for (int i = 0; i < 32; ++i) { const int kk = 2 * i + (lane >> 5); const float g = gain ? gain[k0 + kk] : 1.0f; scr[kk * 33 + (lane & 31)] = __builtin_nontemporal_load(W + (size_t)(k0 + kk) * N + n0 + (lane & 31)) * g; }
     LDS_WAIT(); asm volatile("" ::: "memory");
@@ -495,7 +562,7 @@
 #pragma unroll
     for (int j = 0; j < 4; ++j) { const int n = (lane >> 3) + 8 * j; const LAS float* s = scr + (8 * c) * 33 + n;
         u32x4 o; o.x = pk2(s[0 * 33], s[1 * 33]); o.y = pk2(s[2 * 33], s[3 * 33]); o.z = pk2(s[4 * 33], s[5 * 33]); o.w = pk2(s[6 * 33], s[7 * 33]);
-        *(u32x4*)(WT + (size_t)(drow0 + n) * K + k0 + 8 * c) = o; }
+        *(u32x4*)(WT + (size_t)(drow0 + n) * ldk + koff + k0 + 8 * c) = o; }
     LDS_WAIT(); asm volatile("" ::: "memory");
 }
 
@@ -515,9 +582,9 @@
         int r = it;
         if (r < I1) { p0_transpose_item(a.in[5], 1024, 5632, (bf16_t*)(ws + WS_W1IN), a.in[4], 1, scr, r, lane); continue; } r -= I1;
         if (r < I2) { p0_transpose_item(a.in[6], 2816, 1024, (bf16_t*)(ws + WS_W1OUT), nullptr, 0, scr, r, lane); continue; } r -= I2;
-        if (r < I3) { p0_transpose_item(a.in[8], 1024, 4864, (bf16_t*)(ws + WS_WIN), a.in[7], 0, scr, r, lane); continue; } r -= I3;
-        if (r < I4) { p0_transpose_item(a.in[11], 512, 1024, (bf16_t*)(ws + WS_WATT), nullptr, 0, scr, r, lane); continue; } r -= I4;
-        if (r < I4) { p0_transpose_item(a.in[12], 512, 1024, (bf16_t*)(ws + WS_WREC), nullptr, 0, scr, r, lane); continue; } r -= I4;
+        if (r < I3) { p0_transpose_item(a.in[8], 1024, 4864, (bf16_t*)(ws + WS_WIN), a.in[7], 2, scr, r, lane); continue; } r -= I3;
+        if (r < I4) { p0_transpose_item(a.in[11], 512, 1024, (bf16_t*)(ws + WS_WATT), nullptr, 0, scr, r, lane, 1024, 0); continue; } r -= I4;
+        if (r < I4) { p0_transpose_item(a.in[12], 512, 1024, (bf16_t*)(ws + WS_WATT), nullptr, 0, scr, r, lane, 1024, 512); continue; } r -= I4;
         if (r < I6) { p0_transpose_item(a.in[13], 1024, 1024, (bf16_t*)(ws + WS_WOUT), nullptr, 0, scr, r, lane); continue; } r -= I6;
         if (r < I1) { p0_transpose_item(a.in[15], 1024, 5632, (bf16_t*)(ws + WS_W2IN), a.in[14], 1, scr, r, lane); continue; } r -= I1;
         if (r < I2) { p0_transpose_item(a.in[16], 2816, 1024, (bf16_t*)(ws + WS_W2OUT), nullptr, 0, scr, r, lane); continue; } r -= I2;
@@ -782,7 +849,7 @@
 #pragma unroll
                 for (int c4 = 0; c4 < 4; ++c4) {
                     u32x2 w; w.x = cvtpk_s(O[dt][4 * c4] * rl, O[dt][4 * c4 + 1] * rl); w.y = cvtpk_s(O[dt][4 * c4 + 2] * rl, O[dt][4 * c4 + 3] * rl);
-                    *(u32x2*)(ATT + row * 512 + head * 64 + 32 * dt + 8 * c4 + 4 * hi) = w;
+                    *(u32x2*)(ATT + row * 1024 + head * 64 + 32 * dt + 8 * c4 + 4 * hi) = w;
                 }
             asm volatile("" ::: "memory");
         }
@@ -816,6 +883,7 @@
     const int trow = 32 * tj + l32;
     const int wt = tid >> 3, wp = tid & 7;
     const size_t woff = (R0 + wt) * 512 + h * 128 + wp * 16;
+    const size_t roff = (R0 + wt) * 1024 + 512 + h * 128 + wp * 16;
     f32x16 SA[2];
 #pragma unroll
     for (int x = 0; x < 2; ++x)
@@ -832,7 +900,7 @@
             a0_ = (f32x4){bflo(ov_.x), bfhi(ov_.x), bflo(ov_.y), bfhi(ov_.y)}; a1_ = (f32x4){bflo(ov_.z), bfhi(ov_.z), bflo(ov_.w), bfhi(ov_.w)}; \
             s0_ = (f32x4){bflo(sgw[i_].x), bfhi(sgw[i_].x), bflo(sgw[i_].y), bfhi(sgw[i_].y)}; s1_ = (f32x4){bflo(sgw[i_].z), bfhi(sgw[i_].z), bflo(sgw[i_].w), bfhi(sgw[i_].w)}; \
             a0_ = a0_ * s0_; a1_ = a1_ * s1_; u32x4 w_; w_.x = cvtpk_s(a0_[0], a0_[1]); w_.y = cvtpk_s(a0_[2], a0_[3]); w_.z = cvtpk_s(a1_[0], a1_[1]); w_.w = cvtpk_s(a1_[2], a1_[3]); \
-            *(u32x4*)(REC + woff + (size_t)(cc) * 64 * 512 + 8 * i_) = w_; } } while (0)
+            *(u32x4*)(REC + roff + (size_t)(cc) * 64 * 1024 + 8 * i_) = w_; } } while (0)
     for (int c = 0; c < 32; ++c) {
         f32x2_t fv[8], cpv[8]; f32x2_t run = {1.f, 1.f};
 #pragma unroll
@@ -964,7 +1032,7 @@
 #define FRESH_TID() int tid_ = threadIdx.x; asm volatile("" : "+v"(tid_)); const int tid = tid_, lane = tid & 63, wave = __builtin_amdgcn_readfirstlane(tid >> 6); (void)lane; (void)wave
     unsigned char* ws = a.ws;
     float* ss0 = (float*)(ws + WS_SS); float* ss1 = ss0 + 4 * MTOK; float* ss2 = ss1 + 4 * MTOK; float* ss3 = ss2 + 4 * MTOK; float* ss4 = ss3 + 4 * MTOK;
-    bf16_t* HB = (bf16_t*)(ws + WS_HB); bf16_t* PB = (bf16_t*)(ws + WS_PB); bf16_t* ATT = (bf16_t*)(ws + WS_ATT); bf16_t* REC = (bf16_t*)(ws + WS_REC);
+    bf16_t* HB = (bf16_t*)(ws + WS_HB); bf16_t* PB = (bf16_t*)(ws + WS_PB); bf16_t* ATT = (bf16_t*)(ws + WS_ATT); bf16_t* REC = (bf16_t*)(ws + WS_ATT);
     bf16_t* ACT = (bf16_t*)(ws + WS_ACT); bf16_t* MG = (bf16_t*)(ws + WS_MG); bf16_t* TPB = (bf16_t*)a.out;     bf16_t* H4B = (bf16_t*)(ws + WS_ATT);
     bf16_t* Qb = (bf16_t*)(ws + WS_Q); bf16_t* Kb = (bf16_t*)(ws + WS_K); bf16_t* VT = (bf16_t*)(ws + WS_VT); bf16_t* RQ = (bf16_t*)(ws + WS_RQ); bf16_t* RG = (bf16_t*)(ws + WS_RG);
     bf16_t* RIT = (bf16_t*)(ws + WS_RIT); bf16_t* SG = (bf16_t*)(ws + WS_SG); bf16_t* GA = (bf16_t*)(ws + WS_GA); bf16_t* GB = (bf16_t*)(ws + WS_GB);
@@ -999,10 +1067,8 @@
         }
     }
     xcd_barrier(xbar);
-    { Gemm g{ATT, (const bf16_t*)(ws + WS_WATT), MTOK, DM, 512}; StaticOrder S; S.init(MTOK, DM, G, bx); pg8::EpiGate<false> E{GA, MG};
-      gemm_phase<pg8::EpiGate<false>, StaticOrder, true, true>(lds, g, S, E); }
-    { Gemm g{REC, (const bf16_t*)(ws + WS_WREC), MTOK, DM, 512}; StaticOrder S; S.init(MTOK, DM, G, bx); pg8::EpiGate<true> E{GB, MG};
-      gemm_phase<pg8::EpiGate<true>, StaticOrder, true, true>(lds, g, S, E); }
+    { Gemm g{ATT, (const bf16_t*)(ws + WS_WATT), MTOK, DM, DM}; StaticOrder S; S.init(MTOK, DM, G, bx); pg8::EpiMerge E{GA, GB, MG};
+      gemm_phase<pg8::EpiMerge, StaticOrder, true, true>(lds, g, S, E); }
     xcd_barrier(xbar);
     { Gemm g{MG, (const bf16_t*)(ws + WS_WOUT), MTOK, DM, DM}; StaticOrder S; S.init(MTOK, DM, G, bx); pg8::EpiRes<false> E{nullptr, HB, ss2, 1.0f};
       gemm_phase<pg8::EpiRes<false>, StaticOrder, true, true>(lds, g, S, E); }
```
